# Kernel tuning notes

Measured on AMD Instinct MI355X. Metric: run time of the kernel, lower is better.

The kernel has to match this reference:

```python
"""One layer of a hybrid bidirectional encoder trunk, applied to two request groups with shared weights.

Inputs:  x_prompt (BATCH, SEQ, D_MODEL), x_sample (DEC_BATCH, DEC_SEQ, D_MODEL), per-layer weights stacked on a leading DEPTH axis.
Outputs: (y_prompt (BATCH, SEQ, D_MODEL), y_sample (DEC_BATCH, DEC_SEQ, D_MODEL)).

Layer: h = RMSNorm_pre(x); one combined projection h @ w_in gives q/k/v/SiLU-gate for mixer A (dilated sliding-window
attention, 3 (window, dilation) head groups, ALiBi, groups combined by softmax denominators), q/k/v/SiLU-gate for mixer B
(2-D neighbourhood attention over a GRID_W-wide token grid with learned 2-D relative bias) and two per-channel merge gates.
Each branch output is multiplied by its SiLU gate, projected to D_MODEL, merged by sigmoid gates, projected once more,
post-RMSNormed and added to the residual.
"""
import math
import jax, jax.numpy as jnp
from jax import lax
import numpy as np

D_MODEL = 1024
BATCH = 16
SEQ = 2048
DEPTH = 1
DEC_BATCH = 32
DEC_SEQ = 2048

HEAD_DIM = 64
DIL_PATTERNS = ((128, 1), (512, 4), (2048, 16))
N_GROUPS_A = 3
HEADS_PER_GROUP_A = 6
N_HEADS_A = N_GROUPS_A * HEADS_PER_GROUP_A
WIDTH_A = N_HEADS_A * HEAD_DIM
DA_QBLOCK = 64
N_HEADS_B = 14
WIDTH_B = N_HEADS_B * HEAD_DIM
GRID_W = 64
NA_KH = 8
NA_KW = 16
NA_QCB = 16
IN_COLS = 4 * WIDTH_A + 4 * WIDTH_B + 2 * D_MODEL
SPLIT_POINTS = (WIDTH_A, 2 * WIDTH_A, 3 * WIDTH_A, 4 * WIDTH_A,
                4 * WIDTH_A + WIDTH_B, 4 * WIDTH_A + 2 * WIDTH_B, 4 * WIDTH_A + 3 * WIDTH_B, 4 * WIDTH_A + 4 * WIDTH_B,
                4 * WIDTH_A + 4 * WIDTH_B + D_MODEL)
RMS_EPS = 1e-6
NEG_INF = -1e30


def rms_norm(x, g):
    xf = x.astype(jnp.float32)
    y = xf * lax.rsqrt(jnp.mean(xf * xf, axis=-1, keepdims=True) + RMS_EPS)
    return (y * g.astype(jnp.float32)).astype(x.dtype)


def alibi_slopes():
    return jnp.asarray((2.0 ** (-8.0 * np.arange(1, N_HEADS_A + 1) / N_HEADS_A)).astype(np.float32))


def dilated_window_attention(q, k, v, window, dilation, slopes):
    """Bidirectional dilated sliding window: query t attends t + j*dilation, |j| <= (window/2)/dilation.
    q, k, v: (b, t, h, e); slopes: (h,). Returns outputs (b, t, h, e) and log-denominators (b, t, h)."""
    b, t, h, e = q.shape
    d = dilation
    L = t // d
    half = (window // 2) // d
    qblk = math.gcd(L, DA_QBLOCK)
    nb = L // qblk
    kl = qblk + 2 * half
    qs = q.reshape(b, nb, qblk, d, h, e)
    pad = ((0, 0), (half, half), (0, 0), (0, 0), (0, 0))
    kp = jnp.pad(k.reshape(b, L, d, h, e), pad)
    vp = jnp.pad(v.reshape(b, L, d, h, e), pad)
    kidx = np.arange(nb)[:, None] * qblk + np.arange(kl)[None, :]
    kb = kp[:, kidx]
    vb = vp[:, kidx]
    s = jnp.einsum('bnqrhe,bnkrhe->bnrhqk', qs, kb, preferred_element_type=jnp.float32) * (e ** -0.5)
    off = np.arange(kl)[None, :] - half - np.arange(qblk)[:, None]
    kpos = kidx - half
    valid = (np.abs(off) <= half)[None] & ((kpos >= 0) & (kpos < L))[:, None, :]
    dist = (np.abs(off) * d).astype(np.float32)
    s = s - slopes[:, None, None] * dist
    s = jnp.where(valid[None, :, None, None], s, NEG_INF)
    lse = jax.nn.logsumexp(s, axis=-1)
    p = jnp.exp(s - lse[..., None])
    o = jnp.einsum('bnrhqk,bnkrhe->bnqrhe', p.astype(v.dtype), vb).reshape(b, t, h, e)
    lse = lse.transpose(0, 1, 4, 2, 3).reshape(b, t, h)
    return o, lse


def neighbourhood_attention(q, k, v, rpb):
    """2-D neighbourhood attention on a (ROWS, GRID_W) grid; window min(NA_KH, ROWS) x NA_KW clamped inside the grid.
    q, k, v: (b, t, h, e); rpb: (h, 2*NA_KH-1, 2*NA_KW-1). Returns (b, t, h, e)."""
    b, t, h, e = q.shape
    rows = t // GRID_W
    kh = min(NA_KH, rows)
    kw = NA_KW
    slab = NA_QCB + kw
    ncb = GRID_W // NA_QCB
    r = np.arange(rows)
    rs = np.clip(r - kh // 2, 0, rows - kh)
    key_rows = rs[:, None] + np.arange(kh)[None, :]
    c0 = np.arange(ncb) * NA_QCB
    s0 = np.clip(c0 - kw // 2, 0, GRID_W - slab)
    key_cols = s0[:, None] + np.arange(slab)[None, :]
    nk = kh * slab
    idx = (key_rows[:, None, :, None] * GRID_W + key_cols[None, :, None, :]).reshape(rows, ncb, nk)
    qcol = c0[:, None] + np.arange(NA_QCB)[None, :]
    cs = np.clip(qcol - kw // 2, 0, GRID_W - kw)
    col_valid = (key_cols[:, None, :] >= cs[:, :, None]) & (key_cols[:, None, :] < cs[:, :, None] + kw)
    valid = np.broadcast_to(col_valid[:, :, None, :], (ncb, NA_QCB, kh, slab)).reshape(ncb, NA_QCB, nk)
    dr = key_rows - r[:, None] + NA_KH - 1
    dc = np.clip(key_cols[:, None, :] - qcol[:, :, None], -(kw - 1), kw - 1) + kw - 1
    bias = rpb[:, dr[:, None, None, :, None], dc[None, :, :, None, :]]
    bias = bias.astype(jnp.float32).reshape(h, rows, ncb, NA_QCB, nk).transpose(1, 2, 0, 3, 4)
    qb = q.reshape(b, rows, ncb, NA_QCB, h, e)
    kb = k[:, idx]
    vb = v[:, idx]
    s = jnp.einsum('brcqhe,brckhe->brchqk', qb, kb, preferred_element_type=jnp.float32) * (e ** -0.5)
    s = s + bias[None]
    s = jnp.where(valid[None, None, :, None, :, :], s, NEG_INF)
    p = jax.nn.softmax(s, axis=-1)
    return jnp.einsum('brchqk,brckhe->brcqhe', p.astype(v.dtype), vb).reshape(b, t, h, e)


def encoder_layer(x, norm_pre, w_in, b_gate, rpb, w_proj_a, w_proj_b, w_out, norm_post):
    b, t, _ = x.shape
    hn = rms_norm(x, norm_pre)
    proj = hn @ w_in
    qa, ka, va, za, qb, kb, vb, zb, ga, gb = jnp.split(proj, SPLIT_POINTS, axis=-1)
    qa = qa.reshape(b, t, N_HEADS_A, HEAD_DIM)
    ka = ka.reshape(b, t, N_HEADS_A, HEAD_DIM)
    va = va.reshape(b, t, N_HEADS_A, HEAD_DIM)
    slopes = alibi_slopes()
    outs, lses = [], []
    for g, (window, dilation) in enumerate(DIL_PATTERNS):
        sl = slice(g * HEADS_PER_GROUP_A, (g + 1) * HEADS_PER_GROUP_A)
        o, lse = dilated_window_attention(qa[:, :, sl], ka[:, :, sl], va[:, :, sl], window, dilation,
                                          slopes[g::N_GROUPS_A])
        outs.append(o)
        lses.append(lse)
    alpha = jax.nn.softmax(jnp.stack(lses, axis=0), axis=0)
    oa = jnp.concatenate([o * alpha[g][..., None].astype(o.dtype) for g, o in enumerate(outs)], axis=2)
    ya = (oa.reshape(b, t, WIDTH_A) * jax.nn.silu(za)) @ w_proj_a
    ob = neighbourhood_attention(qb.reshape(b, t, N_HEADS_B, HEAD_DIM), kb.reshape(b, t, N_HEADS_B, HEAD_DIM),
                                 vb.reshape(b, t, N_HEADS_B, HEAD_DIM), rpb)
    yb = (ob.reshape(b, t, WIDTH_B) * jax.nn.silu(zb)) @ w_proj_b
    merged = jax.nn.sigmoid(ga + b_gate[0]) * ya + jax.nn.sigmoid(gb + b_gate[1]) * yb
    out = merged @ w_out
    return x + rms_norm(out, norm_post)


def setup_inputs(seed: int = 0) -> dict:
    key = jax.random.key(seed)
    ks = jax.random.split(key, 10)
    f32 = jnp.float32
    return {
        "x_prompt": jax.random.normal(ks[0], (BATCH, SEQ, D_MODEL), f32),
        "x_sample": jax.random.normal(ks[1], (DEC_BATCH, DEC_SEQ, D_MODEL), f32),
        "norm_pre": 1.0 + 0.1 * jax.random.normal(ks[2], (DEPTH, D_MODEL), f32),
        "w_in": jax.random.normal(ks[3], (DEPTH, D_MODEL, IN_COLS), f32) * D_MODEL ** -0.5,
        "b_gate": 0.1 * jax.random.normal(ks[4], (DEPTH, 2, D_MODEL), f32),
        "rpb": 0.1 * jax.random.normal(ks[5], (DEPTH, N_HEADS_B, 2 * NA_KH - 1, 2 * NA_KW - 1), f32),
        "w_proj_a": jax.random.normal(ks[6], (DEPTH, WIDTH_A, D_MODEL), f32) * WIDTH_A ** -0.5,
        "w_proj_b": jax.random.normal(ks[7], (DEPTH, WIDTH_B, D_MODEL), f32) * WIDTH_B ** -0.5,
        "w_out": jax.random.normal(ks[8], (DEPTH, D_MODEL, D_MODEL), f32) * D_MODEL ** -0.5,
        "norm_post": 1.0 + 0.1 * jax.random.normal(ks[9], (DEPTH, D_MODEL), f32),
    }


def reference(x_prompt, x_sample, norm_pre, w_in, b_gate, rpb, w_proj_a, w_proj_b, w_out, norm_post):
    y_prompt = x_prompt
    y_sample = x_sample
    for l in range(DEPTH):
        y_prompt = encoder_layer(y_prompt, norm_pre[l], w_in[l], b_gate[l], rpb[l], w_proj_a[l], w_proj_b[l],
                                 w_out[l], norm_post[l])
        y_sample = encoder_layer(y_sample, norm_pre[l], w_in[l], b_gate[l], rpb[l], w_proj_a[l], w_proj_b[l],
                                 w_out[l], norm_post[l])
    return (y_prompt, y_sample)
```

## Files before the change

kernel.hip:

```cpp
#include <hip/hip_runtime.h>
#include <hip/hip_cooperative_groups.h>
#include <cstdio>
#include <cstdint>
namespace cg = cooperative_groups;

constexpr int DM = 1024, SEQ = 2048, NSEQ = 48, MTOT = NSEQ * SEQ;
constexpr int SLAB_SEQ = 16, MS = SLAB_SEQ * SEQ, NSLAB = NSEQ / SLAB_SEQ;
constexpr int WA = 1152, WB = 896, INC = 10240, GW = WA + WB;
constexpr int C_QA = 0, C_KA = 1152, C_VA = 2304, C_ZA = 3456, C_QB = 4608, C_KB = 5504, C_VB = 6400, C_ZB = 7296, C_GA = 8192, C_GB = 9216;
constexpr int NHA = 18, NHB = 14;
constexpr float LOG2E = 1.4426950408889634f;
constexpr float QSCALE = 0.125f * LOG2E;
constexpr float RMS_EPS = 1e-6f;

namespace pg8 {
#define PG8_LAS __attribute__((address_space(3)))
typedef unsigned short bf16_t;
typedef short bf16x8 __attribute__((ext_vector_type(8)));
typedef float f32x4 __attribute__((ext_vector_type(4)));
typedef unsigned u32x4 __attribute__((ext_vector_type(4)));
constexpr int BM = 256, BK = 64, HALF = 128, HTB = HALF * BK * 2, STAGE_BYTES = 8 * HTB, NXCD = 8, WGM = 8;

__host__ __device__ __forceinline__ int lds_byte(int r, int c) { const int st = (r >> 4) * 2 + (c >> 5), rr = r & 15, cc = c & 31, ob = rr * 64 + cc * 2; return st * 1024 + (ob ^ (((ob >> 9) & 1) << 5)); }
__host__ __device__ __forceinline__ void stage_rc(int b, int& R, int& C) { const int st = b / 1024, sb = b % 1024, swz = sb ^ (((sb >> 9) & 1) << 5); R = (st >> 1) * 16 + swz / 64; C = (st & 1) * 32 + (swz % 64) / 2; }
__host__ __device__ __forceinline__ int perm32(int rho) { const int n = rho >> 4, i = rho & 15; return 8 * (i >> 2) + 4 * n + (i & 3); }

struct Unit { int pm, pn; };
struct Gemm { const bf16_t* A; const bf16_t* Bt; int M, N, K; };

struct StaticOrder {
    int nM, nN, nwg, G, c;
    __host__ __device__ void init(int M, int N, int G_, int c_) { nM = M / BM; nN = N / BM; nwg = nM * nN; G = G_; c = c_; }
    __host__ __device__ bool next(int i, Unit& u) const {
        const long L = (long)i * G + c; if (L >= nwg) return false;
        int wgid = (int)L; { const int q = nwg / NXCD, r = nwg % NXCD, xcd = wgid % NXCD, off = wgid / NXCD; wgid = (xcd < r ? xcd * (q + 1) : r * (q + 1) + (xcd - r) * q) + off; }
        const int nig = WGM * nN, gid = wgid / nig, fm = gid * WGM, gsz = (nM - fm) < WGM ? (nM - fm) : WGM;
        u.pm = fm + ((wgid % nig) % gsz); u.pn = (wgid % nig) / gsz; return true;
    }
};

__device__ __forceinline__ unsigned cvt_pk_bf16(float lo, float hi) { unsigned r; asm volatile("v_cvt_pk_bf16_f32 %0, %1, %2" : "=v"(r) : "v"(lo), "v"(hi)); return r; }
__device__ __forceinline__ float bf_lo(unsigned u) { return __uint_as_float(u << 16); }
__device__ __forceinline__ float bf_hi(unsigned u) { return __uint_as_float(u & 0xffff0000u); }
__device__ __forceinline__ float sigmoidf_(float x) { return __builtin_amdgcn_rcpf(1.0f + __builtin_amdgcn_exp2f(-x * LOG2E)); }

struct EpiProj {
    static constexpr bool PERM = true, HOOK = false; static constexpr int HOOK_T = -1;
    bf16_t* O; const float* bgate;
    __device__ __forceinline__ void mid(f32x4 (&acc)[2][2][4][2], const Unit& u, int wr, int wc, int fr, int fq) const {}
    __device__ __forceinline__ void operator()(const f32x4 (&acc)[2][2][4][2], const Unit& u, int wr, int wc, int fr, int fq) const {
        const int row0 = u.pm * BM + wr * 64 + fr; const int col0 = u.pn * BM + wc * 32 + 8 * fq;
        const bool gate = u.pn >= 32;
        f32x4 bv[2][2];
#pragma unroll
        for (int bj = 0; bj < 2; ++bj)
#pragma unroll
            for (int n = 0; n < 2; ++n) bv[bj][n] = gate ? *(const f32x4*)(bgate + (col0 - C_GA) + bj * HALF + 4 * n) : (f32x4){0.f, 0.f, 0.f, 0.f};
#pragma unroll
        for (int ai = 0; ai < 2; ++ai)
#pragma unroll
            for (int m = 0; m < 4; ++m) { bf16_t* rowp = O + (size_t)(row0 + ai * HALF + m * 16) * INC + col0;
#pragma unroll
                for (int bj = 0; bj < 2; ++bj) { f32x4 v0 = acc[ai][bj][m][0], v1 = acc[ai][bj][m][1];
                    if (gate) { v0 = v0 + bv[bj][0]; v1 = v1 + bv[bj][1];
#pragma unroll
                        for (int e = 0; e < 4; ++e) { v0[e] = sigmoidf_(v0[e]); v1[e] = sigmoidf_(v1[e]); } }
                    u32x4 w; w.x = cvt_pk_bf16(v0[0], v0[1]); w.y = cvt_pk_bf16(v0[2], v0[3]); w.z = cvt_pk_bf16(v1[0], v1[1]); w.w = cvt_pk_bf16(v1[2], v1[3]);
                    *(u32x4*)(rowp + bj * HALF) = w; } }
    }
};
struct EpiGate {
    static constexpr bool PERM = true, HOOK = true; static constexpr int HOOK_T = WA / BK;
    const bf16_t* P; bf16_t* O;
    __device__ __forceinline__ void mid(f32x4 (&acc)[2][2][4][2], const Unit& u, int wr, int wc, int fr, int fq) const {
        int z = 0; asm volatile("" : "+v"(z));
        const unsigned off0 = (unsigned)(((u.pm * BM + wr * 64 + fr + z) * INC + u.pn * BM + wc * 32 + 8 * fq) * 2);
        const char* pb = (const char*)P;
#pragma unroll
        for (int ai = 0; ai < 2; ++ai)
#pragma unroll
            for (int m = 0; m < 4; ++m) { const unsigned off = off0 + (unsigned)((ai * HALF + m * 16) * INC * 2);
#pragma unroll
                for (int bj = 0; bj < 2; ++bj) {
                    const u32x4 a = *(const u32x4*)(pb + off + (C_GA + bj * HALF) * 2), b = *(const u32x4*)(pb + off + (C_GB + bj * HALF) * 2);
                    f32x4 r0, r1;
                    r0[0] = bf_lo(a.x) * __builtin_amdgcn_rcpf(bf_lo(b.x)); r0[1] = bf_hi(a.x) * __builtin_amdgcn_rcpf(bf_hi(b.x));
                    r0[2] = bf_lo(a.y) * __builtin_amdgcn_rcpf(bf_lo(b.y)); r0[3] = bf_hi(a.y) * __builtin_amdgcn_rcpf(bf_hi(b.y));
                    r1[0] = bf_lo(a.z) * __builtin_amdgcn_rcpf(bf_lo(b.z)); r1[1] = bf_hi(a.z) * __builtin_amdgcn_rcpf(bf_hi(b.z));
                    r1[2] = bf_lo(a.w) * __builtin_amdgcn_rcpf(bf_lo(b.w)); r1[3] = bf_hi(a.w) * __builtin_amdgcn_rcpf(bf_hi(b.w));
                    acc[ai][bj][m][0] = acc[ai][bj][m][0] * r0; acc[ai][bj][m][1] = acc[ai][bj][m][1] * r1; }
                asm volatile("" ::: "memory"); }
    }
    __device__ __forceinline__ void operator()(const f32x4 (&acc)[2][2][4][2], const Unit& u, int wr, int wc, int fr, int fq) const {
        const int row0 = u.pm * BM + wr * 64 + fr; const int col0 = u.pn * BM + wc * 32 + 8 * fq;
#pragma unroll
        for (int ai = 0; ai < 2; ++ai)
#pragma unroll
            for (int m = 0; m < 4; ++m) { const size_t row = (size_t)(row0 + ai * HALF + m * 16); const bf16_t* gp = P + row * INC + C_GB + col0; bf16_t* op = O + row * DM + col0;
#pragma unroll
                for (int bj = 0; bj < 2; ++bj) { const u32x4 b = *(const u32x4*)(gp + bj * HALF);
                    const f32x4 v0 = acc[ai][bj][m][0], v1 = acc[ai][bj][m][1];
                    u32x4 w; w.x = cvt_pk_bf16(v0[0] * bf_lo(b.x), v0[1] * bf_hi(b.x)); w.y = cvt_pk_bf16(v0[2] * bf_lo(b.y), v0[3] * bf_hi(b.y));
                    w.z = cvt_pk_bf16(v1[0] * bf_lo(b.z), v1[1] * bf_hi(b.z)); w.w = cvt_pk_bf16(v1[2] * bf_lo(b.w), v1[3] * bf_hi(b.w));
                    *(u32x4*)(op + bj * HALF) = w; } }
    }
};
struct EpiOut {
    static constexpr bool PERM = true, HOOK = false; static constexpr int HOOK_T = -1;
    float* T; float* ss;
    __device__ __forceinline__ void mid(f32x4 (&acc)[2][2][4][2], const Unit& u, int wr, int wc, int fr, int fq) const {}
    __device__ __forceinline__ void operator()(const f32x4 (&acc)[2][2][4][2], const Unit& u, int wr, int wc, int fr, int fq) const {
        const int row0 = u.pm * BM + wr * 64 + fr; const int col0 = u.pn * BM + wc * 32 + 8 * fq;
#pragma unroll
        for (int ai = 0; ai < 2; ++ai)
#pragma unroll
            for (int m = 0; m < 4; ++m) { const size_t row = (size_t)(row0 + ai * HALF + m * 16); float* op = T + row * DM + col0; float s = 0.f;
#pragma unroll
                for (int bj = 0; bj < 2; ++bj) { const f32x4 v0 = acc[ai][bj][m][0], v1 = acc[ai][bj][m][1];
                    s += (v0[0] * v0[0] + v0[1] * v0[1]) + (v0[2] * v0[2] + v0[3] * v0[3]) + (v1[0] * v1[0] + v1[1] * v1[1]) + (v1[2] * v1[2] + v1[3] * v1[3]);
                    *(f32x4*)(op + bj * HALF) = v0; *(f32x4*)(op + bj * HALF + 4) = v1; }
                s += __shfl_xor(s, 16); s += __shfl_xor(s, 32);
                if (fq == 0) atomicAdd(ss + row, s); }
    }
};

template <class Epi, class Sched, bool ALIGN_EPI = true>
__device__ __forceinline__ void gemm_phase(PG8_LAS unsigned char* lds, const Gemm g, const Sched& S, const Epi& E) {
    int tid = threadIdx.x; asm volatile("" : "+v"(tid));
    const int wid = __builtin_amdgcn_readfirstlane(tid >> 6), lane = tid & 63, wr = wid >> 2, wc = wid & 3, fr = lane & 15, fq = lane >> 4;
    const int K = g.K, nt = K / BK;
    unsigned voffA[2], voffB[2];
#pragma unroll
    for (int i = 0; i < 2; ++i) { int R, C; stage_rc(tid * 16 + i * 8192, R, C); const int Rb = Epi::PERM ? ((R & ~31) + perm32(R & 31)) : R;
        voffA[i] = (unsigned)(R * K + C) * 2u; voffB[i] = (unsigned)(Rb * K + C) * 2u; }
    const size_t kstep = (size_t)(BK * 2);
    const size_t hstep = (size_t)HALF * K * 2;
    const size_t tstep = 2 * hstep;
    const unsigned ldsw = (unsigned)wid * 1024u;
    const int aoff = lds_byte(wr * 64 + fr, fq * 8), boff = lds_byte(wc * 32 + fr, fq * 8);
#define PG8_SA(b, h) (((b) * 2 + (h)) * HTB)
#define PG8_SB(b, h) ((4 + (b) * 2 + (h)) * HTB)
#define PG8_STAGE(bufoff, gbase, voff) do { _Pragma("unroll") for (int _i = 0; _i < 2; ++_i) \
        __builtin_amdgcn_global_load_lds((const unsigned*)((const char*)(gbase) + (voff)[_i]), (PG8_LAS unsigned*)(lds + (bufoff) + ldsw + _i * 8192), 16, 0, 0); } while (0)
#define PG8_LDA(dst, b, h) do { _Pragma("unroll") for (int m = 0; m < 4; ++m) _Pragma("unroll") for (int k = 0; k < 2; ++k) dst[m][k] = *(const PG8_LAS bf16x8*)(lds + PG8_SA(b, h) + aoff + m * 2048 + k * 1024); } while (0)
#define PG8_LDB(dst, b, h) do { _Pragma("unroll") for (int n = 0; n < 2; ++n) _Pragma("unroll") for (int k = 0; k < 2; ++k) dst[n][k] = *(const PG8_LAS bf16x8*)(lds + PG8_SB(b, h) + boff + n * 2048 + k * 1024); } while (0)
#define PG8_MMA(ai, bj, At, Bt) do { __builtin_amdgcn_s_setprio(1); _Pragma("unroll") for (int m = 0; m < 4; ++m) _Pragma("unroll") for (int n = 0; n < 2; ++n) _Pragma("unroll") for (int k = 0; k < 2; ++k) \
        acc[ai][bj][m][n] = __builtin_amdgcn_mfma_f32_16x16x32_bf16(Bt[n][k], At[m][k], acc[ai][bj][m][n], 0, 0, 0); __builtin_amdgcn_s_setprio(0); } while (0)
#define PG8_WAIT_V(n) asm volatile("s_waitcnt vmcnt(" #n ")" ::: "memory")
#define PG8_WAIT_L(n) asm volatile("s_waitcnt lgkmcnt(" #n ")" ::: "memory")
#define PG8_BAR __builtin_amdgcn_s_barrier()
#define PG8_SCHED __builtin_amdgcn_sched_barrier(0)
    Unit cur, nxt; int ui = 0;
    if (!S.next(0, cur)) return;
    f32x4 acc[2][2][4][2];
#pragma unroll
    for (int a = 0; a < 2; ++a)
#pragma unroll
        for (int b = 0; b < 2; ++b)
#pragma unroll
            for (int m = 0; m < 4; ++m)
#pragma unroll
                for (int n = 0; n < 2; ++n) acc[a][b][m][n] = (f32x4){0.f, 0.f, 0.f, 0.f};
    bf16x8 At[4][2], B0[2][2], B1[2][2];
    const char* cA = (const char*)g.A + (size_t)cur.pm * tstep; const char* cB = (const char*)g.Bt + (size_t)cur.pn * tstep;
    PG8_STAGE(PG8_SB(0, 0), cB, voffB); PG8_STAGE(PG8_SB(0, 1), cB + hstep, voffB); PG8_STAGE(PG8_SA(0, 0), cA, voffA); PG8_STAGE(PG8_SA(0, 1), cA + hstep, voffA);
    if (wr == 1) PG8_BAR;
    PG8_WAIT_V(2); PG8_BAR;
    PG8_STAGE(PG8_SB(1, 0), cB + kstep, voffB); PG8_STAGE(PG8_SA(1, 0), cA + kstep, voffA); PG8_STAGE(PG8_SB(1, 1), cB + hstep + kstep, voffB);
    PG8_WAIT_V(6); PG8_BAR;
    for (;;) {
        const bool has_next = S.next(ui + 1, nxt);
        const char* nA = has_next ? (const char*)g.A + (size_t)nxt.pm * tstep : cA; const char* nB = has_next ? (const char*)g.Bt + (size_t)nxt.pn * tstep : cB;
        for (int t = 0; t < nt; t += 2) {
            const bool last = (t == nt - 2);
            const char* a1 = cA + (size_t)(t + 1) * kstep;
            const char* a2 = last ? nA : cA + (size_t)(t + 2) * kstep; const char* b2 = last ? nB : cB + (size_t)(t + 2) * kstep;
            const char* a3 = a2 + kstep; const char* b3 = b2 + kstep;
            if constexpr (Epi::HOOK) { if (t == Epi::HOOK_T) { E.mid(acc, cur, wr, wc, fr, fq); PG8_WAIT_V(0); PG8_SCHED; } }
            PG8_LDB(B0, 0, 0); PG8_LDB(B1, 0, 1); PG8_SCHED; PG8_LDA(At, 0, 0); PG8_STAGE(PG8_SA(1, 1), a1 + hstep, voffA);
            PG8_WAIT_V(8); PG8_WAIT_L(0); PG8_BAR; PG8_MMA(0, 0, At, B0); PG8_MMA(0, 1, At, B1); PG8_BAR; PG8_SCHED;
            PG8_LDA(At, 0, 1); PG8_STAGE(PG8_SB(0, 0), b2, voffB); PG8_STAGE(PG8_SB(0, 1), b2 + hstep, voffB); PG8_STAGE(PG8_SA(0, 0), a2, voffA);
            PG8_WAIT_V(8); PG8_WAIT_L(0); PG8_BAR; PG8_MMA(1, 0, At, B0); PG8_MMA(1, 1, At, B1); PG8_BAR; PG8_SCHED;
            PG8_LDB(B0, 1, 0); PG8_LDB(B1, 1, 1); PG8_SCHED; PG8_LDA(At, 1, 0); PG8_STAGE(PG8_SA(0, 1), a2 + hstep, voffA);
            PG8_WAIT_V(8); PG8_WAIT_L(0); PG8_BAR; PG8_MMA(0, 0, At, B0); PG8_MMA(0, 1, At, B1); PG8_BAR; PG8_SCHED;
            PG8_LDA(At, 1, 1); PG8_STAGE(PG8_SB(1, 0), b3, voffB); PG8_STAGE(PG8_SB(1, 1), b3 + hstep, voffB); PG8_STAGE(PG8_SA(1, 0), a3, voffA);
            PG8_WAIT_V(8); PG8_WAIT_L(0); PG8_BAR; PG8_MMA(1, 0, At, B0); PG8_MMA(1, 1, At, B1); PG8_BAR; PG8_SCHED;
        }
        if constexpr (ALIGN_EPI) { if (wr == 0) PG8_BAR; }
        E(acc, cur, wr, wc, fr, fq);
        if (!has_next) break;
#pragma unroll
        for (int a = 0; a < 2; ++a)
#pragma unroll
            for (int b = 0; b < 2; ++b)
#pragma unroll
                for (int m = 0; m < 4; ++m)
#pragma unroll
                    for (int n = 0; n < 2; ++n) acc[a][b][m][n] = (f32x4){0.f, 0.f, 0.f, 0.f};
        cur = nxt; cA = nA; cB = nB; ++ui;
        if constexpr (ALIGN_EPI) { if (wr == 1) PG8_BAR; }
    }
    PG8_WAIT_V(0);
    if constexpr (!ALIGN_EPI) { if (wr == 0) PG8_BAR; }
    PG8_BAR;
#undef PG8_SA
#undef PG8_SB
#undef PG8_STAGE
#undef PG8_LDA
#undef PG8_LDB
#undef PG8_MMA
#undef PG8_WAIT_V
#undef PG8_WAIT_L
#undef PG8_BAR
#undef PG8_SCHED
}
}

constexpr int NWAVES = 8, NTHR = NWAVES * 64;
constexpr size_t MiB = 1u << 20;
constexpr size_t WS_CTL = 0, CTL_ZERO_BYTES = 1 * MiB;
constexpr size_t WS_WIN = 2 * MiB, WS_WAB = 22 * MiB, WS_WOUT = 26 * MiB, WS_SS = 28 * MiB, WS_LSE = 29 * MiB;
constexpr size_t WS_XN = 32 * MiB, WS_PROJ = 96 * MiB, WS_G = 736 * MiB, WS_MG = 864 * MiB, WS_END = 928 * MiB;
static_assert(WS_XN + (size_t)MS * DM * 2 <= WS_PROJ && WS_PROJ + (size_t)MS * INC * 2 <= WS_G && WS_G + (size_t)MS * GW * 2 <= WS_MG && WS_MG + (size_t)MS * DM * 2 <= WS_END, "d_ws map");
static_assert(WS_LSE + (size_t)MS * NHA * 4 <= WS_XN, "lse map");
constexpr int LDS_BYTES = 147456;

#define LAS __attribute__((address_space(3)))
typedef unsigned short bf16;
typedef unsigned v4u __attribute__((ext_vector_type(4)));
typedef float f32x4 __attribute__((ext_vector_type(4)));
#define LDS_WAIT() asm volatile("s_waitcnt lgkmcnt(0)" ::: "memory")
__device__ __forceinline__ unsigned f2bf(float f) { unsigned u = __builtin_bit_cast(unsigned, f); return (u + 0x7fffu + ((u >> 16) & 1u)) >> 16; }
__device__ __forceinline__ unsigned pk2(float lo, float hi) { return f2bf(lo) | (f2bf(hi) << 16); }
__device__ __forceinline__ float bflo(unsigned u) { return __uint_as_float(u << 16); }
__device__ __forceinline__ float bfhi(unsigned u) { return __uint_as_float(u & 0xffff0000u); }
__device__ __forceinline__ float wave_sum(float v) {
#pragma unroll
    for (int o = 1; o < 64; o <<= 1) v += __shfl_xor(v, o);
    return v;
}

__device__ __forceinline__ void p0_transpose_item(const float* W, int K, int N, bf16* WT, int ldt, int koff, bool win, LAS float* scr, int item, int lane) {
    const int nblk = N / 32, kb = item / nblk, nb = item % nblk, k0 = 64 * kb, n0 = 32 * nb;
    const float sc = (win && ((n0 < C_KA) || (n0 >= C_QB && n0 < C_KB))) ? QSCALE : 1.0f;
#pragma unroll 8
    for (int i = 0; i < 32; ++i) { const int kk = 2 * i + (lane >> 5); scr[kk * 33 + (lane & 31)] = W[(size_t)(k0 + kk) * N + n0 + (lane & 31)] * sc; }
    LDS_WAIT(); asm volatile("" ::: "memory");
    const int c = lane & 7;
#pragma unroll
    for (int j = 0; j < 4; ++j) { const int n = (lane >> 3) + 8 * j; const LAS float* s = scr + (8 * c) * 33 + n;
        v4u o; o.x = pk2(s[0 * 33], s[1 * 33]); o.y = pk2(s[2 * 33], s[3 * 33]); o.z = pk2(s[4 * 33], s[5 * 33]); o.w = pk2(s[6 * 33], s[7 * 33]);
        *(v4u*)(WT + (size_t)(n0 + n) * ldt + koff + k0 + 8 * c) = o; }
    LDS_WAIT(); asm volatile("" ::: "memory");
}
__device__ __forceinline__ void rms_row_to_bf16(const float* xrow, const float* g, bf16* orow, int lane) {
    const f32x4* xr = (const f32x4*)xrow + lane; const f32x4* gr = (const f32x4*)g + lane;
    f32x4 v[4]; float s = 0.f;
#pragma unroll
    for (int j = 0; j < 4; ++j) { v[j] = xr[64 * j]; s += (v[j].x * v[j].x + v[j].y * v[j].y) + (v[j].z * v[j].z + v[j].w * v[j].w); }
    const float rstd = 1.f / sqrtf(wave_sum(s) * (1.f / DM) + RMS_EPS);
    unsigned long long* o8 = (unsigned long long*)orow + lane;
#pragma unroll
    for (int j = 0; j < 4; ++j) { const f32x4 gg = gr[64 * j];
        o8[64 * j] = (unsigned long long)pk2(v[j].x * rstd * gg.x, v[j].y * rstd * gg.y) | ((unsigned long long)pk2(v[j].z * rstd * gg.z, v[j].w * rstd * gg.w) << 32); }
}

__device__ __forceinline__ void ld_row64(const bf16* p, float (&f)[64]) {
#pragma unroll
    for (int c = 0; c < 8; ++c) { const v4u w = *(const v4u*)(p + 8 * c);
        f[8 * c + 0] = bflo(w.x); f[8 * c + 1] = bfhi(w.x); f[8 * c + 2] = bflo(w.y); f[8 * c + 3] = bfhi(w.y);
        f[8 * c + 4] = bflo(w.z); f[8 * c + 5] = bfhi(w.z); f[8 * c + 6] = bflo(w.w); f[8 * c + 7] = bfhi(w.w); }
}
__device__ __forceinline__ float dot_row64(const bf16* p, const float (&q)[64]) {
    float s0 = 0.f, s1 = 0.f;
#pragma unroll
    for (int c = 0; c < 8; ++c) { const v4u w = *(const v4u*)(p + 8 * c);
        s0 += q[8 * c + 0] * bflo(w.x); s1 += q[8 * c + 1] * bfhi(w.x); s0 += q[8 * c + 2] * bflo(w.y); s1 += q[8 * c + 3] * bfhi(w.y);
        s0 += q[8 * c + 4] * bflo(w.z); s1 += q[8 * c + 5] * bfhi(w.z); s0 += q[8 * c + 6] * bflo(w.w); s1 += q[8 * c + 7] * bfhi(w.w); }
    return s0 + s1;
}
__device__ __forceinline__ void axpy_row64(const bf16* p, float a, float (&o)[64]) {
#pragma unroll
    for (int c = 0; c < 8; ++c) { const v4u w = *(const v4u*)(p + 8 * c);
        o[8 * c + 0] += a * bflo(w.x); o[8 * c + 1] += a * bfhi(w.x); o[8 * c + 2] += a * bflo(w.y); o[8 * c + 3] += a * bfhi(w.y);
        o[8 * c + 4] += a * bflo(w.z); o[8 * c + 5] += a * bfhi(w.z); o[8 * c + 6] += a * bflo(w.w); o[8 * c + 7] += a * bfhi(w.w); }
}
__device__ __forceinline__ float siluf_(float x) { return x * __builtin_amdgcn_rcpf(1.0f + __builtin_amdgcn_exp2f(-x * LOG2E)); }

__device__ __forceinline__ void naive_attn_a(const bf16* P, bf16* G, float* LSE, long gtid, long nthr) {
    for (long idx = gtid; idx < (long)MS * NHA; idx += nthr) {
        const int hA = (int)(idx / MS), row = (int)(idx % MS), g = hA / 6, j = hA % 6;
        const int d = (g == 0) ? 1 : (g == 1 ? 4 : 16), L = SEQ / d;
        const int sb = row / SEQ, t = row % SEQ, mq = t / d, r = t % d;
        const float slope = exp2f(-8.0f * (float)(g + 3 * j + 1) / 18.0f) * LOG2E * (float)d;
        float q[64], o[64];
        ld_row64(P + (size_t)row * INC + C_QA + hA * 64, q);
#pragma unroll
        for (int e = 0; e < 64; ++e) o[e] = 0.f;
        float m = -1e30f, l = 0.f;
        const int lo = mq - 64 < 0 ? 0 : mq - 64, hi = mq + 64 > L - 1 ? L - 1 : mq + 64;
        for (int mk = lo; mk <= hi; ++mk) {
            const size_t krow = (size_t)(sb * SEQ + mk * d + r);
            const int off = mk > mq ? mk - mq : mq - mk;
            const float s = dot_row64(P + krow * INC + C_KA + hA * 64, q) - slope * (float)off;
            const float mn = fmaxf(m, s), cr = __builtin_amdgcn_exp2f(m - mn), p = __builtin_amdgcn_exp2f(s - mn);
            l = l * cr + p; m = mn;
#pragma unroll
            for (int e = 0; e < 64; ++e) o[e] *= cr;
            axpy_row64(P + krow * INC + C_VA + hA * 64, p, o);
        }
        const float rl = 1.0f / l;
        bf16* op = G + (size_t)row * GW + hA * 64;
#pragma unroll
        for (int c = 0; c < 8; ++c) { v4u w; w.x = pk2(o[8 * c] * rl, o[8 * c + 1] * rl); w.y = pk2(o[8 * c + 2] * rl, o[8 * c + 3] * rl); w.z = pk2(o[8 * c + 4] * rl, o[8 * c + 5] * rl); w.w = pk2(o[8 * c + 6] * rl, o[8 * c + 7] * rl); *(v4u*)(op + 8 * c) = w; }
        LSE[(size_t)row * NHA + hA] = m + log2f(l);
    }
}
__device__ __forceinline__ void naive_attn_b(const bf16* P, bf16* G, const float* rpb, long gtid, long nthr) {
    for (long idx = gtid; idx < (long)MS * NHB; idx += nthr) {
        const int h = (int)(idx / MS), row = (int)(idx % MS);
        const int sb = row / SEQ, t = row % SEQ, r = t / 64, c = t % 64;
        const int rs = r - 4 < 0 ? 0 : (r - 4 > 24 ? 24 : r - 4), cs = c - 8 < 0 ? 0 : (c - 8 > 48 ? 48 : c - 8);
        float q[64], o[64];
        ld_row64(P + (size_t)row * INC + C_QB + h * 64, q);
#pragma unroll
        for (int e = 0; e < 64; ++e) o[e] = 0.f;
        float m = -1e30f, l = 0.f;
        for (int kk = 0; kk < 128; ++kk) {
            const int kr = rs + (kk >> 4), kc = cs + (kk & 15);
            const size_t krow = (size_t)(sb * SEQ + kr * 64 + kc);
            const float bias = rpb[(h * 15 + (kr - r + 7)) * 31 + (kc - c + 15)] * LOG2E;
            const float s = dot_row64(P + krow * INC + C_KB + h * 64, q) + bias;
            const float mn = fmaxf(m, s), cr = __builtin_amdgcn_exp2f(m - mn), p = __builtin_amdgcn_exp2f(s - mn);
            l = l * cr + p; m = mn;
#pragma unroll
            for (int e = 0; e < 64; ++e) o[e] *= cr;
            axpy_row64(P + krow * INC + C_VB + h * 64, p, o);
        }
        const float rl = 1.0f / l;
        float z[64]; ld_row64(P + (size_t)row * INC + C_ZB + h * 64, z);
        bf16* op = G + (size_t)row * GW + WA + h * 64;
#pragma unroll
        for (int cc = 0; cc < 8; ++cc) { v4u w;
            w.x = pk2(o[8 * cc] * rl * siluf_(z[8 * cc]), o[8 * cc + 1] * rl * siluf_(z[8 * cc + 1])); w.y = pk2(o[8 * cc + 2] * rl * siluf_(z[8 * cc + 2]), o[8 * cc + 3] * rl * siluf_(z[8 * cc + 3]));
            w.z = pk2(o[8 * cc + 4] * rl * siluf_(z[8 * cc + 4]), o[8 * cc + 5] * rl * siluf_(z[8 * cc + 5])); w.w = pk2(o[8 * cc + 6] * rl * siluf_(z[8 * cc + 6]), o[8 * cc + 7] * rl * siluf_(z[8 * cc + 7]));
            *(v4u*)(op + 8 * cc) = w; }
    }
}
__device__ __forceinline__ void combine_a(const bf16* P, bf16* G, const float* LSE, long gtid, long nthr) {
    for (long idx = gtid; idx < (long)MS * NHA * 8; idx += nthr) {
        const int c8 = (int)(idx & 7), hA = (int)((idx >> 3) % NHA), row = (int)((idx >> 3) / NHA), j = hA % 6;
        const float l0 = LSE[(size_t)row * NHA + j], l1 = LSE[(size_t)row * NHA + 6 + j], l2 = LSE[(size_t)row * NHA + 12 + j], lm = fmaxf(l0, fmaxf(l1, l2));
        const float e0 = __builtin_amdgcn_exp2f(l0 - lm), e1 = __builtin_amdgcn_exp2f(l1 - lm), e2 = __builtin_amdgcn_exp2f(l2 - lm);
        const float mine = hA < 6 ? e0 : (hA < 12 ? e1 : e2), alpha = mine / (e0 + e1 + e2);
        bf16* gp = G + (size_t)row * GW + hA * 64 + c8 * 8; const v4u o = *(const v4u*)gp, z = *(const v4u*)(P + (size_t)row * INC + C_ZA + hA * 64 + c8 * 8);
        v4u w; w.x = pk2(bflo(o.x) * alpha * siluf_(bflo(z.x)), bfhi(o.x) * alpha * siluf_(bfhi(z.x))); w.y = pk2(bflo(o.y) * alpha * siluf_(bflo(z.y)), bfhi(o.y) * alpha * siluf_(bfhi(z.y)));
        w.z = pk2(bflo(o.z) * alpha * siluf_(bflo(z.z)), bfhi(o.z) * alpha * siluf_(bfhi(z.z))); w.w = pk2(bflo(o.w) * alpha * siluf_(bflo(z.w)), bfhi(o.w) * alpha * siluf_(bfhi(z.w)));
        *(v4u*)gp = w;
    }
}


typedef short bf16x8v __attribute__((ext_vector_type(8)));
typedef float f32x16 __attribute__((ext_vector_type(16)));
typedef short s16x4 __attribute__((ext_vector_type(4)));
constexpr int ATT_VSLOT = 0, ATT_RPB = 65536, ATT_LSE = ATT_RPB + 26112, ATT_ITEM = ATT_LSE + 6144;
constexpr int NA_UNITS = SLAB_SEQ * 6 * 4;
constexpr int NB_ITEMS = SLAB_SEQ * NHB * 8;
__device__ __forceinline__ s16x4 vtr(LAS const char* p) { return __builtin_bit_cast(s16x4, __builtin_amdgcn_ds_read_tr16_b64_v4i16((LAS s16x4*)p)); }
__device__ __forceinline__ unsigned cvtpk(float lo, float hi) { unsigned r; asm volatile("v_cvt_pk_bf16_f32 %0, %1, %2" : "=v"(r) : "v"(lo), "v"(hi)); return r; }
__device__ __forceinline__ int clampi(int v, int lo, int hi) { return v < lo ? lo : (v > hi ? hi : v); }

__device__ __forceinline__ f32x16 qk_tile(const bf16x8v (&kf)[4], const bf16x8v (&qf)[4]) {
    f32x16 sT;
#pragma unroll
    for (int e = 0; e < 16; ++e) sT[e] = 0.f;
#pragma unroll
    for (int s4 = 0; s4 < 4; ++s4) sT = __builtin_amdgcn_mfma_f32_32x32x16_bf16(kf[s4], qf[s4], sT, 0, 0, 0);
    return sT;
}
__device__ __forceinline__ void softmax_pv(f32x16& sT, f32x16 (&oT)[2], float& m, float& l, LAS const char* vtrb) {
    float tm = fmaxf(fmaxf(sT[0], sT[1]), fmaxf(sT[2], sT[3]));
#pragma unroll
    for (int e = 4; e < 16; e += 4) tm = fmaxf(tm, fmaxf(fmaxf(sT[e], sT[e + 1]), fmaxf(sT[e + 2], sT[e + 3])));
    tm = fmaxf(tm, __shfl_xor(tm, 32));
    const float mn = fmaxf(m, tm), cr = __builtin_amdgcn_exp2f(m - mn); m = mn;
    float ps = 0.f;
#pragma unroll
    for (int e = 0; e < 16; ++e) { sT[e] = __builtin_amdgcn_exp2f(sT[e] - mn); ps += sT[e]; }
    l = l * cr + ps;
#pragma unroll
    for (int e = 0; e < 16; ++e) { oT[0][e] *= cr; oT[1][e] *= cr; }
    bf16x8v pf[2];
#pragma unroll
    for (int s2 = 0; s2 < 2; ++s2) { v4u w; w.x = cvtpk(sT[8 * s2 + 0], sT[8 * s2 + 1]); w.y = cvtpk(sT[8 * s2 + 2], sT[8 * s2 + 3]); w.z = cvtpk(sT[8 * s2 + 4], sT[8 * s2 + 5]); w.w = cvtpk(sT[8 * s2 + 6], sT[8 * s2 + 7]); pf[s2] = __builtin_bit_cast(bf16x8v, w); }
#pragma unroll
    for (int dt = 0; dt < 2; ++dt)
#pragma unroll
        for (int s2 = 0; s2 < 2; ++s2) { const s16x4 lo = vtr(vtrb + dt * 2048 + s2 * 1024), hi = vtr(vtrb + dt * 2048 + s2 * 1024 + 512);
            const bf16x8v vf = (bf16x8v){lo[0], lo[1], lo[2], lo[3], hi[0], hi[1], hi[2], hi[3]};
            oT[dt] = __builtin_amdgcn_mfma_f32_32x32x16_bf16(vf, pf[s2], oT[dt], 0, 0, 0); }
}
#define ATT_VWRITE(slot, vc) do { _Pragma("unroll") for (int i_ = 0; i_ < 4; ++i_) { const int idx_ = i_ * 64 + lane, key_ = idx_ >> 3, cc_ = idx_ & 7; \
        *(LAS v4u*)((slot) + (cc_ >> 2) * 2048 + key_ * 64 + (cc_ & 3) * 16) = vc[i_]; } } while (0)

__device__ __forceinline__ void attn_a_wave_unit(const bf16* P, bf16* G, LAS float* lseT, LAS char* vslots, int sb, int j, int c, int wu, int lane) {
    const int g = wu >> 4, u = wu & 15, dsh = 2 * g, d = 1 << dsh, Lq = SEQ >> dsh;
    const int r = u & (d - 1), n = u >> dsh, m0 = (512 >> dsh) * c + 32 * n, hA = g * 6 + j;
    const float slope_d = __builtin_amdgcn_exp2f(-8.0f * (float)(g + 3 * j + 1) / 18.0f) * LOG2E * (float)d;
    const int r32 = lane & 31, hi = lane >> 5;
    const size_t seqrow = (size_t)sb * SEQ;
    const int tq = (m0 + r32) * d + r;
    const bf16* qp = P + (seqrow + tq) * INC + C_QA + hA * 64 + 8 * hi;
    bf16x8v qf[4];
#pragma unroll
    for (int s4 = 0; s4 < 4; ++s4) qf[s4] = *(const bf16x8v*)(qp + 16 * s4);
    const bf16* kbase = P + seqrow * INC + C_KA + hA * 64 + 8 * hi; const bf16* vbase = P + seqrow * INC + C_VA + hA * 64;
    f32x16 oT[2];
#pragma unroll
    for (int e = 0; e < 16; ++e) { oT[0][e] = 0.f; oT[1][e] = 0.f; }
    float m = -1e30f, l = 0.f;
    bf16x8v kfn[4]; v4u vcn[4];
#define A_ISSUE(kt) do { const int mk_ = clampi(m0 - 64 + 32 * (kt) + r32, 0, Lq - 1); const bf16* kp_ = kbase + (size_t)(mk_ * d + r) * INC; \
        _Pragma("unroll") for (int s4 = 0; s4 < 4; ++s4) kfn[s4] = *(const bf16x8v*)(kp_ + 16 * s4); \
        _Pragma("unroll") for (int i_ = 0; i_ < 4; ++i_) { const int idx_ = i_ * 64 + lane, key_ = idx_ >> 3, cc_ = idx_ & 7; const int mv_ = clampi(m0 - 64 + 32 * (kt) + key_, 0, Lq - 1); \
            vcn[i_] = *(const v4u*)(vbase + (size_t)(mv_ * d + r) * INC + cc_ * 8); } } while (0)
    A_ISSUE(0);
    LAS const char* vtr0 = vslots + ((lane >> 4) & 1) * 32 + (lane & 3) * 8 + (4 * hi + ((lane & 15) >> 2)) * 64;
    for (int kt = 0; kt < 5; ++kt) {
        bf16x8v kf[4]; v4u vc[4];
#pragma unroll
        for (int s4 = 0; s4 < 4; ++s4) { kf[s4] = kfn[s4]; vc[s4] = vcn[s4]; }
        if (kt < 4) A_ISSUE(kt + 1);
        LAS char* slot = vslots + (kt & 1) * 4096;
        ATT_VWRITE(slot, vc);
        f32x16 sT = qk_tile(kf, qf);
        const int ob = 32 * kt - 64 - r32 + 4 * hi, mb = m0 - 64 + 32 * kt + 4 * hi;
#pragma unroll
        for (int e = 0; e < 16; ++e) { const int ko = (e & 3) + 8 * (e >> 2), off = ob + ko, mk = mb + ko, ao = off < 0 ? -off : off;
            const bool valid = (ao <= 64) && (mk >= 0) && (mk < Lq);
            sT[e] = valid ? sT[e] - slope_d * (float)ao : -1e30f; }
        softmax_pv(sT, oT, m, l, vtr0 + (kt & 1) * 4096);
    }
#undef A_ISSUE
    const float lt = l + __shfl_xor(l, 32), inv = 1.0f / lt;
    bf16* op = G + (seqrow + tq) * GW + hA * 64 + 4 * hi;
#pragma unroll
    for (int dt = 0; dt < 2; ++dt)
#pragma unroll
        for (int g4 = 0; g4 < 4; ++g4) { unsigned long long w = (unsigned long long)cvtpk(oT[dt][4 * g4] * inv, oT[dt][4 * g4 + 1] * inv) | ((unsigned long long)cvtpk(oT[dt][4 * g4 + 2] * inv, oT[dt][4 * g4 + 3] * inv) << 32);
            *(unsigned long long*)(op + 32 * dt + 8 * g4) = w; }
    if (hi == 0) lseT[(tq - 512 * c) * 3 + g] = m + __builtin_amdgcn_logf(lt);
}
__device__ __forceinline__ void attn_b_wave_unit(const bf16* P, bf16* G, LAS const float* rpbL, LAS char* vslots, int sb, int h, int rp, int cb, int lane) {
    const int r32 = lane & 31, hi = lane >> 5;
    const int r0 = 2 * rp, qr = r0 + (r32 >> 4), qc = 16 * cb + (r32 & 15);
    const int rs_q = clampi(qr - 4, 0, 24), cs_q = clampi(qc - 8, 0, 48);
    const int rsA = clampi(r0 - 4, 0, 24), rsB = clampi(r0 - 3, 0, 24), nk = rsB - rsA + 8, s0 = clampi(16 * cb - 8, 0, 32);
    const size_t seqrow = (size_t)sb * SEQ;
    const int tq = qr * 64 + qc;
    const bf16* qp = P + (seqrow + tq) * INC + C_QB + h * 64 + 8 * hi;
    bf16x8v qf[4];
#pragma unroll
    for (int s4 = 0; s4 < 4; ++s4) qf[s4] = *(const bf16x8v*)(qp + 16 * s4);
    const bf16* kbase = P + (seqrow + s0) * INC + C_KB + h * 64 + 8 * hi; const bf16* vbase = P + (seqrow + s0) * INC + C_VB + h * 64;
    f32x16 oT[2];
#pragma unroll
    for (int e = 0; e < 16; ++e) { oT[0][e] = 0.f; oT[1][e] = 0.f; }
    float m = -1e30f, l = 0.f;
    bf16x8v kfn[4]; v4u vcn[4];
#define B_ISSUE(kt) do { const bf16* kp_ = kbase + (size_t)((rsA + (kt)) * 64 + r32) * INC; \
        _Pragma("unroll") for (int s4 = 0; s4 < 4; ++s4) kfn[s4] = *(const bf16x8v*)(kp_ + 16 * s4); \
        _Pragma("unroll") for (int i_ = 0; i_ < 4; ++i_) { const int idx_ = i_ * 64 + lane, key_ = idx_ >> 3, cc_ = idx_ & 7; \
            vcn[i_] = *(const v4u*)(vbase + (size_t)((rsA + (kt)) * 64 + key_) * INC + cc_ * 8); } } while (0)
    B_ISSUE(0);
    LAS const char* vtr0 = vslots + ((lane >> 4) & 1) * 32 + (lane & 3) * 8 + (4 * hi + ((lane & 15) >> 2)) * 64;
    for (int kt = 0; kt < nk; ++kt) {
        bf16x8v kf[4]; v4u vc[4];
#pragma unroll
        for (int s4 = 0; s4 < 4; ++s4) { kf[s4] = kfn[s4]; vc[s4] = vcn[s4]; }
        if (kt + 1 < nk) B_ISSUE(kt + 1);
        LAS char* slot = vslots + (kt & 1) * 4096;
        ATT_VWRITE(slot, vc);
        f32x16 sT = qk_tile(kf, qf);
        const int kr = rsA + kt; const bool rowv = (kr >= rs_q) && (kr < rs_q + 8);
        LAS const float* brow = rpbL + (h * 15 + (kr - qr + 7)) * 31;
#pragma unroll
        for (int e = 0; e < 16; ++e) { const int kc = s0 + 4 * hi + (e & 3) + 8 * (e >> 2);
            const bool valid = rowv && (kc >= cs_q) && (kc < cs_q + 16);
            const float bias = brow[clampi(kc - qc, -15, 15) + 15];
            sT[e] = valid ? sT[e] + bias : -1e30f; }
        softmax_pv(sT, oT, m, l, vtr0 + (kt & 1) * 4096);
    }
#undef B_ISSUE
    const float lt = l + __shfl_xor(l, 32), inv = 1.0f / lt;
    const bf16* zp = P + (seqrow + tq) * INC + C_ZB + h * 64 + 4 * hi;
    bf16* op = G + (seqrow + tq) * GW + WA + h * 64 + 4 * hi;
#pragma unroll
    for (int dt = 0; dt < 2; ++dt)
#pragma unroll
        for (int g4 = 0; g4 < 4; ++g4) { const unsigned long long z = *(const unsigned long long*)(zp + 32 * dt + 8 * g4); const unsigned zl = (unsigned)z, zh = (unsigned)(z >> 32);
            unsigned long long w = (unsigned long long)cvtpk(oT[dt][4 * g4] * inv * siluf_(bflo(zl)), oT[dt][4 * g4 + 1] * inv * siluf_(bfhi(zl))) |
                                   ((unsigned long long)cvtpk(oT[dt][4 * g4 + 2] * inv * siluf_(bflo(zh)), oT[dt][4 * g4 + 3] * inv * siluf_(bfhi(zh))) << 32);
            *(unsigned long long*)(op + 32 * dt + 8 * g4) = w; }
}
__device__ __forceinline__ void mixer_phase(LAS unsigned char* L, const bf16* P, bf16* G, const float* rpb, unsigned* ctr, int tid) {
    const int lane = tid & 63, wave = __builtin_amdgcn_readfirstlane(tid >> 6);
    LAS float* rpbL = (LAS float*)(L + ATT_RPB); LAS float* lseT = (LAS float*)(L + ATT_LSE); volatile LAS int* itemw = (volatile LAS int*)(L + ATT_ITEM);
    LAS char* vslots = (LAS char*)(L + ATT_VSLOT + wave * 8192);
    for (int i = tid; i < NHB * 15 * 31; i += NTHR) rpbL[i] = rpb[i] * LOG2E;
    for (;;) {
        __syncthreads();
        if (tid == 0) *itemw = (int)atomicAdd(ctr, 1u);
        __syncthreads();
        const int item = __builtin_amdgcn_readfirstlane(*itemw);
        if (item >= NA_UNITS + NB_ITEMS) break;
        if (item < NA_UNITS) {
            const int sb = item / 24, j = (item / 4) % 6, c = item & 3;
            for (int i = 0; i < 6; ++i) attn_a_wave_unit(P, G, lseT, vslots, sb, j, c, wave + 8 * i, lane);
            __syncthreads();
            const size_t row0 = (size_t)sb * SEQ + 512 * c;
            for (int e = tid; e < 512 * 24; e += NTHR) {
                const int tok = e / 24, rem = e - tok * 24, g = rem >> 3, c8 = rem & 7, hA = g * 6 + j;
                const float l0 = lseT[tok * 3], l1 = lseT[tok * 3 + 1], l2 = lseT[tok * 3 + 2], lm = fmaxf(l0, fmaxf(l1, l2));
                const float e0 = __builtin_amdgcn_exp2f(l0 - lm), e1 = __builtin_amdgcn_exp2f(l1 - lm), e2 = __builtin_amdgcn_exp2f(l2 - lm);
                const float alpha = (g == 0 ? e0 : (g == 1 ? e1 : e2)) / (e0 + e1 + e2);
                bf16* gp = G + (row0 + tok) * GW + hA * 64 + c8 * 8; const v4u o = *(const v4u*)gp, z = *(const v4u*)(P + (row0 + tok) * INC + C_ZA + hA * 64 + c8 * 8);
                v4u w; w.x = pk2(bflo(o.x) * alpha * siluf_(bflo(z.x)), bfhi(o.x) * alpha * siluf_(bfhi(z.x))); w.y = pk2(bflo(o.y) * alpha * siluf_(bflo(z.y)), bfhi(o.y) * alpha * siluf_(bfhi(z.y)));
                w.z = pk2(bflo(o.z) * alpha * siluf_(bflo(z.z)), bfhi(o.z) * alpha * siluf_(bfhi(z.z))); w.w = pk2(bflo(o.w) * alpha * siluf_(bflo(z.w)), bfhi(o.w) * alpha * siluf_(bfhi(z.w)));
                *(v4u*)gp = w;
            }
        } else {
            const int it = item - NA_UNITS, sb = it / (NHB * 8), h = (it >> 3) % NHB, pr = it & 7;
            attn_b_wave_unit(P, G, rpbL, vslots, sb, h, 2 * pr + (wave >> 2), wave & 3, lane);
        }
    }
}


#define XB_TMO      128
#define XB_XCNT(j)  (256  + 64 * (j))
#define XB_XSUB(j)  (1280 + 64 * (j))
#define XB_XGEN(j)  (2304 + 64 * (j))
#define XB_TOP      3328
#define XB_TOPGEN   3392
#define XCD_BAR_WORDS 3456
#define XB_SPIN_CAP (1u << 18)
__device__ __forceinline__ unsigned xb_ld(unsigned* p)              { return __hip_atomic_load(p, __ATOMIC_RELAXED, __HIP_MEMORY_SCOPE_AGENT); }
__device__ __forceinline__ unsigned xb_add(unsigned* p, unsigned v) { return __hip_atomic_fetch_add(p, v, __ATOMIC_RELAXED, __HIP_MEMORY_SCOPE_AGENT); }
__device__ __forceinline__ unsigned xb_xcc_id() { return (unsigned)__builtin_amdgcn_s_getreg((3 << 11) | 20) & 0xFu; }
#define XB_SPIN(cond, bar) do { unsigned _sp = 0; while (cond) { __builtin_amdgcn_s_sleep(1); \
    if ((++_sp & 255u) == 0u) { if (xb_ld(&(bar)[XB_TMO])) break; if (_sp > XB_SPIN_CAP) { atomicAdd(&(bar)[XB_TMO], 1u); break; } } } } while (0)
struct XcdBarrier { unsigned* bar; unsigned x; volatile LAS unsigned* st; };
__device__ __forceinline__ XcdBarrier xcd_barrier_post(unsigned* bar, volatile LAS unsigned* st) {
    XcdBarrier b; b.bar = bar; b.x = xb_xcc_id(); b.st = st;
    if (threadIdx.x == 0) (void)xb_add(&bar[XB_XCNT(b.x)], 1u);
    return b;
}
__device__ __forceinline__ void xcd_barrier_complete(unsigned* bar, unsigned x, unsigned& nloc, unsigned& nx) {
    const unsigned G = gridDim.x * gridDim.y * gridDim.z;
    unsigned sum, cnt, mine, sp = 0u;
    for (;;) {
        sum = 0u; cnt = 0u; mine = 0u;
#pragma unroll
        for (unsigned j = 0; j < 16; ++j) { const unsigned c = xb_ld(&bar[XB_XCNT(j)]); sum += c; cnt += (c > 0u) ? 1u : 0u; mine = (j == x) ? c : mine; }
        if (sum == G) break;
        __builtin_amdgcn_s_sleep(1);
        if ((++sp & 255u) == 0u) { if (xb_ld(&bar[XB_TMO])) break; if (sp > XB_SPIN_CAP) { atomicAdd(&bar[XB_TMO], 1u); break; } }
    }
    nloc = mine > 0u ? mine : 1u; nx = cnt > 0u ? cnt : 1u;
}
__device__ __forceinline__ void xcd_barrier(const XcdBarrier& b) {
    asm volatile("s_waitcnt vmcnt(0)" ::: "memory");
    __syncthreads();
    if (threadIdx.x == 0) {
        unsigned* bar = b.bar;
        __builtin_amdgcn_s_waitcnt(0);
        unsigned nloc = b.st[0], nx = b.st[1];
        if (nloc == 0u) { xcd_barrier_complete(bar, b.x, nloc, nx); b.st[0] = nloc; b.st[1] = nx; }
        const unsigned old = xb_add(&bar[XB_XSUB(b.x)], 1u);
        const unsigned gen = old / nloc;
        if (old + 1u == (gen + 1u) * nloc) {
            __builtin_amdgcn_fence(__ATOMIC_RELEASE, "agent");
            asm volatile("s_waitcnt vmcnt(0)" ::: "memory");
            const unsigned og = xb_add(&bar[XB_TOP], 1u);
            const unsigned tg = og / nx;
            if (og + 1u == (tg + 1u) * nx) xb_add(&bar[XB_TOPGEN], 1u);
            else XB_SPIN(xb_ld(&bar[XB_TOPGEN]) == tg, bar);
            __builtin_amdgcn_fence(__ATOMIC_ACQUIRE, "agent");
            xb_add(&bar[XB_XGEN(b.x)], 1u);
            asm volatile("s_waitcnt vmcnt(0)" ::: "memory");
        } else {
            XB_SPIN(xb_ld(&bar[XB_XGEN(b.x)]) == gen, bar);
            __builtin_amdgcn_fence(__ATOMIC_ACQUIRE, "agent");
            asm volatile("s_waitcnt vmcnt(0)" ::: "memory");
        }
    }
    __syncthreads();
}

struct Args { const float* in[10]; float* out; unsigned char* ws; };
__global__ void __launch_bounds__(NTHR, 2) fwd_megakernel(Args args) {
    extern __shared__ __attribute__((aligned(16))) unsigned char lds[];
    cg::grid_group grid = cg::this_grid();
    LAS unsigned char* L = (LAS unsigned char*)lds;
    volatile LAS unsigned* MISC = (volatile LAS unsigned*)(L + LDS_BYTES - 64);
    if (threadIdx.x < 16) MISC[threadIdx.x] = 0u;
    __syncthreads();
    XcdBarrier xbar = xcd_barrier_post((unsigned*)(args.ws + WS_CTL) + 4096, MISC + 8);
#define GRID_BAR() xcd_barrier(xbar)
    const int G = gridDim.x, bx = blockIdx.x;
    const int NGW = G * NWAVES; const long nthr = (long)G * NTHR;
#define PHASE_IDS() int tid = threadIdx.x; asm volatile("" : "+v"(tid)); const int lane = tid & 63, wave = __builtin_amdgcn_readfirstlane(tid >> 6), gw = bx * NWAVES + wave; const long gtid = (long)bx * NTHR + tid; (void)lane; (void)gw; (void)gtid
    unsigned char* ws = args.ws;
    const float *xp = args.in[0], *xs = args.in[1], *norm_pre = args.in[2], *w_in = args.in[3], *b_gate = args.in[4], *rpb = args.in[5], *w_pa = args.in[6], *w_pb = args.in[7], *w_out = args.in[8], *norm_post = args.in[9];
    bf16* WIN = (bf16*)(ws + WS_WIN); bf16* WAB = (bf16*)(ws + WS_WAB); bf16* WOUT = (bf16*)(ws + WS_WOUT);
    float* SS = (float*)(ws + WS_SS); float* LSE = (float*)(ws + WS_LSE); unsigned* CTR = (unsigned*)(ws + WS_CTL);
    bf16* XN = (bf16*)(ws + WS_XN); bf16* PROJ = (bf16*)(ws + WS_PROJ); bf16* GB_ = (bf16*)(ws + WS_G); bf16* MG = (bf16*)(ws + WS_MG);

    {
        PHASE_IDS();
        LAS float* scr = (LAS float*)(L + wave * 16384);
        constexpr int I_IN = (DM / 64) * (INC / 32), I_A = (WA / 64) * (DM / 32), I_B = (WB / 64) * (DM / 32), I_O = (DM / 64) * (DM / 32);
        for (int it = gw; it < I_IN + I_A + I_B + I_O; it += NGW) {
            int r = it;
            if (r < I_IN) { p0_transpose_item(w_in, DM, INC, WIN, DM, 0, true, scr, r, lane); continue; } r -= I_IN;
            if (r < I_A) { p0_transpose_item(w_pa, WA, DM, WAB, GW, 0, false, scr, r, lane); continue; } r -= I_A;
            if (r < I_B) { p0_transpose_item(w_pb, WB, DM, WAB, GW, WA, false, scr, r, lane); continue; } r -= I_B;
            p0_transpose_item(w_out, DM, DM, WOUT, DM, 0, false, scr, r, lane);
        }
        for (long i = gtid; i < MTOT; i += nthr) SS[i] = 0.f;
        if (gtid < 64) CTR[gtid] = 0u;
    }
    for (int s = 0; s < NSLAB; ++s) {
        const float* xsl = (s == 0) ? xp : xs + (size_t)(s - 1) * MS * DM;
        float* osl = args.out + (size_t)s * MS * DM;
        float* sssl = SS + (size_t)s * MS;
        const bf16 *XNp = XN, *WINp = WIN, *WABp = WAB, *WOUTp = WOUT, *MGp = MG; bf16* Gp = GB_;
        asm volatile("" : "+s"(XNp), "+s"(WINp), "+s"(WABp), "+s"(WOUTp), "+s"(MGp), "+s"(Gp));
        { PHASE_IDS(); for (int m = gw; m < MS; m += NGW) rms_row_to_bf16(xsl + (size_t)m * DM, norm_pre, XN + (size_t)m * DM, lane); }
        if (s == 0) grid.sync(); else GRID_BAR();
        { pg8::Gemm g{XNp, WINp, MS, INC, DM}; pg8::StaticOrder S; S.init(MS, INC, G, bx); pg8::EpiProj E{PROJ, b_gate};
          pg8::gemm_phase<pg8::EpiProj, pg8::StaticOrder>(L, g, S, E); }
        GRID_BAR();
#ifdef NAIVE_MIXERS
        { PHASE_IDS(); naive_attn_a(PROJ, GB_, LSE, gtid, nthr); }
        { PHASE_IDS(); naive_attn_b(PROJ, GB_, rpb, gtid, nthr); }
        GRID_BAR();
        { PHASE_IDS(); combine_a(PROJ, GB_, LSE, gtid, nthr); }
#else
        { PHASE_IDS(); mixer_phase(L, PROJ, GB_, rpb, CTR + s, tid); }
#endif
        GRID_BAR();
        { pg8::Gemm g{Gp, WABp, MS, DM, GW}; pg8::StaticOrder S; S.init(MS, DM, G, bx); pg8::EpiGate E{PROJ, MG};
          pg8::gemm_phase<pg8::EpiGate, pg8::StaticOrder>(L, g, S, E); }
        GRID_BAR();
        { pg8::Gemm g{MGp, WOUTp, MS, DM, DM}; pg8::StaticOrder S; S.init(MS, DM, G, bx); pg8::EpiOut E{osl, sssl};
          pg8::gemm_phase<pg8::EpiOut, pg8::StaticOrder>(L, g, S, E); }
        GRID_BAR();
        { PHASE_IDS();
        for (int m = gw; m < MS; m += NGW) {
            const float rstd = 1.f / sqrtf(sssl[m] * (1.f / DM) + RMS_EPS);
            const f32x4* xr = (const f32x4*)(xsl + (size_t)m * DM) + lane; f32x4* tr = (f32x4*)(osl + (size_t)m * DM) + lane; const f32x4* gr = (const f32x4*)norm_post + lane;
#pragma unroll
            for (int j = 0; j < 4; ++j) { const f32x4 t = tr[64 * j], x = xr[64 * j], gg = gr[64 * j]; tr[64 * j] = x + t * rstd * gg; }
        } }
    }
}

extern "C" void kernel_launch(void* const* d_in, const int* in_sizes, int n_in, void* d_out, int out_size, void* d_ws, size_t ws_size, hipStream_t stream) {
    static int grid = 0;
    if (grid == 0) {
        if (n_in != 10 || out_size != MTOT * DM || ws_size < WS_END) { fprintf(stderr, "kernel_launch: bad shapes: n_in %d out %d ws %zu (need %zu)\n", n_in, out_size, ws_size, (size_t)WS_END); grid = -1; return; }
        int dev = 0, cus = 0, per_cu = 0;
        hipGetDevice(&dev); hipDeviceGetAttribute(&cus, hipDeviceAttributeMultiprocessorCount, dev);
        if (hipFuncSetAttribute((const void*)fwd_megakernel, hipFuncAttributeMaxDynamicSharedMemorySize, LDS_BYTES) != hipSuccess) { fprintf(stderr, "kernel_launch: hipFuncSetAttribute failed\n"); grid = -1; return; }
        hipOccupancyMaxActiveBlocksPerMultiprocessor(&per_cu, (const void*)fwd_megakernel, NTHR, LDS_BYTES);
        if (per_cu < 1) { fprintf(stderr, "kernel_launch: occupancy query says %d blocks per CU\n", per_cu); per_cu = 1; }
        (void)hipGetLastError();
        grid = cus;
    }
    if (grid < 0) return;
    if (hipMemsetAsync((char*)d_ws + WS_CTL, 0, 65536, stream) != hipSuccess) { fprintf(stderr, "kernel_launch: memset failed\n"); return; }
    Args a{};
    for (int i = 0; i < 10; ++i) a.in[i] = (const float*)d_in[i];
    a.out = (float*)d_out; a.ws = (unsigned char*)d_ws;
    void* kargs[] = {&a};
    hipError_t e = hipLaunchCooperativeKernel((const void*)fwd_megakernel, dim3(grid), dim3(NTHR), kargs, LDS_BYTES, stream);
    if (e != hipSuccess) fprintf(stderr, "cooperative launch failed: %s (grid %d)\n", hipGetErrorString(e), grid);
}
```

Measured before the change: 4.353 ms.

## Store projection output head-major and pad attention loads, barriers and softmax

The input-projection epilogue now writes q/k/v/z columns in a head-major layout (one contiguous 64-wide slab per head) and the gate columns to a separate 2048-pitch region. The gate GEMM and mixer kernels are updated to read from these layouts. Contiguous per-head layout is meant to make the strided key/value gathers in the attention mixers cheaper than the old 10240-element row pitch. The change also triple-buffers the attention K/V loads, adds column masking and permlane32 swaps to the softmax, batches loads in the mixer-A combine loop, pads the relative-bias table, removes the naive fallback path, and makes thread-id and barrier-leader computation scalar/cheaper. Together these touch many parts of the kernel and raise the risk of layout mismatches.

```diff
diff --git a/kernel.hip b/kernel.hip
--- a/kernel.hip
+++ b/kernel.hip
@@ -9,6 +9,8 @@
 constexpr int WA = 1152, WB = 896, INC = 10240, GW = WA + WB;
 constexpr int C_QA = 0, C_KA = 1152, C_VA = 2304, C_ZA = 3456, C_QB = 4608, C_KB = 5504, C_VB = 6400, C_ZB = 7296, C_GA = 8192, C_GB = 9216;
 constexpr int NHA = 18, NHB = 14;
+constexpr int H_QA = 0, H_KA = 18, H_VA = 36, H_ZA = 54, H_QB = 72, H_KB = 86, H_VB = 100, H_ZB = 114, GPITCH = 2048;
+constexpr size_t PG_OFF = (size_t)128 * MS * 64;
 constexpr float LOG2E = 1.4426950408889634f;
 constexpr float QSCALE = 0.125f * LOG2E;
 constexpr float RMS_EPS = 1e-6f;
@@ -59,14 +61,18 @@
 #pragma unroll
         for (int ai = 0; ai < 2; ++ai)
 #pragma unroll
-            for (int m = 0; m < 4; ++m) { bf16_t* rowp = O + (size_t)(row0 + ai * HALF + m * 16) * INC + col0;
+            for (int m = 0; m < 4; ++m) { const int row = row0 + ai * HALF + m * 16;
 #pragma unroll
                 for (int bj = 0; bj < 2; ++bj) { f32x4 v0 = acc[ai][bj][m][0], v1 = acc[ai][bj][m][1];
+                    const int c = col0 + bj * HALF;
+                    bf16_t* dst;
                     if (gate) { v0 = v0 + bv[bj][0]; v1 = v1 + bv[bj][1];
 #pragma unroll
-                        for (int e = 0; e < 4; ++e) { v0[e] = sigmoidf_(v0[e]); v1[e] = sigmoidf_(v1[e]); } }
+                        for (int e = 0; e < 4; ++e) { v0[e] = sigmoidf_(v0[e]); v1[e] = sigmoidf_(v1[e]); }
+                        dst = O + PG_OFF + (size_t)row * GPITCH + (c - C_GA); }
+                    else dst = O + ((size_t)(c >> 6) * MS + row) * 64 + (c & 63);
                     u32x4 w; w.x = cvt_pk_bf16(v0[0], v0[1]); w.y = cvt_pk_bf16(v0[2], v0[3]); w.z = cvt_pk_bf16(v1[0], v1[1]); w.w = cvt_pk_bf16(v1[2], v1[3]);
-                    *(u32x4*)(rowp + bj * HALF) = w; } }
+                    *(u32x4*)dst = w; } }
     }
 };
 struct EpiGate {
@@ -74,15 +80,15 @@
     const bf16_t* P; bf16_t* O;
     __device__ __forceinline__ void mid(f32x4 (&acc)[2][2][4][2], const Unit& u, int wr, int wc, int fr, int fq) const {
         int z = 0; asm volatile("" : "+v"(z));
-        const unsigned off0 = (unsigned)(((u.pm * BM + wr * 64 + fr + z) * INC + u.pn * BM + wc * 32 + 8 * fq) * 2);
-        const char* pb = (const char*)P;
+        const unsigned off0 = (unsigned)(((u.pm * BM + wr * 64 + fr + z) * GPITCH + u.pn * BM + wc * 32 + 8 * fq) * 2);
+        const char* pb = (const char*)(P + PG_OFF);
 #pragma unroll
         for (int ai = 0; ai < 2; ++ai)
 #pragma unroll
-            for (int m = 0; m < 4; ++m) { const unsigned off = off0 + (unsigned)((ai * HALF + m * 16) * INC * 2);
+            for (int m = 0; m < 4; ++m) { const unsigned off = off0 + (unsigned)((ai * HALF + m * 16) * GPITCH * 2);
 #pragma unroll
                 for (int bj = 0; bj < 2; ++bj) {
-                    const u32x4 a = *(const u32x4*)(pb + off + (C_GA + bj * HALF) * 2), b = *(const u32x4*)(pb + off + (C_GB + bj * HALF) * 2);
+                    const u32x4 a = *(const u32x4*)(pb + off + (bj * HALF) * 2), b = *(const u32x4*)(pb + off + (DM + bj * HALF) * 2);
                     f32x4 r0, r1;
                     r0[0] = bf_lo(a.x) * __builtin_amdgcn_rcpf(bf_lo(b.x)); r0[1] = bf_hi(a.x) * __builtin_amdgcn_rcpf(bf_hi(b.x));
                     r0[2] = bf_lo(a.y) * __builtin_amdgcn_rcpf(bf_lo(b.y)); r0[3] = bf_hi(a.y) * __builtin_amdgcn_rcpf(bf_hi(b.y));
@@ -96,7 +102,7 @@
 #pragma unroll
         for (int ai = 0; ai < 2; ++ai)
 #pragma unroll
-            for (int m = 0; m < 4; ++m) { const size_t row = (size_t)(row0 + ai * HALF + m * 16); const bf16_t* gp = P + row * INC + C_GB + col0; bf16_t* op = O + row * DM + col0;
+            for (int m = 0; m < 4; ++m) { const size_t row = (size_t)(row0 + ai * HALF + m * 16); const bf16_t* gp = P + PG_OFF + row * GPITCH + DM + col0; bf16_t* op = O + row * DM + col0;
 #pragma unroll
                 for (int bj = 0; bj < 2; ++bj) { const u32x4 b = *(const u32x4*)(gp + bj * HALF);
                     const f32x4 v0 = acc[ai][bj][m][0], v1 = acc[ai][bj][m][1];
@@ -125,8 +131,8 @@
 };
 
 template <class Epi, class Sched, bool ALIGN_EPI = true>
-__device__ __forceinline__ void gemm_phase(PG8_LAS unsigned char* lds, const Gemm g, const Sched& S, const Epi& E) {
-    int tid = threadIdx.x; asm volatile("" : "+v"(tid));
+__device__ __forceinline__ void gemm_phase(PG8_LAS unsigned char* lds, const Gemm g, const Sched& S, const Epi& E, int tid) {
+    asm volatile("" : "+v"(tid));
     const int wid = __builtin_amdgcn_readfirstlane(tid >> 6), lane = tid & 63, wr = wid >> 2, wc = wid & 3, fr = lane & 15, fq = lane >> 4;
     const int K = g.K, nt = K / BK;
     unsigned voffA[2], voffB[2];
@@ -265,106 +271,13 @@
         o8[64 * j] = (unsigned long long)pk2(v[j].x * rstd * gg.x, v[j].y * rstd * gg.y) | ((unsigned long long)pk2(v[j].z * rstd * gg.z, v[j].w * rstd * gg.w) << 32); }
 }
 
-__device__ __forceinline__ void ld_row64(const bf16* p, float (&f)[64]) {
-#pragma unroll
-    for (int c = 0; c < 8; ++c) { const v4u w = *(const v4u*)(p + 8 * c);
-        f[8 * c + 0] = bflo(w.x); f[8 * c + 1] = bfhi(w.x); f[8 * c + 2] = bflo(w.y); f[8 * c + 3] = bfhi(w.y);
-        f[8 * c + 4] = bflo(w.z); f[8 * c + 5] = bfhi(w.z); f[8 * c + 6] = bflo(w.w); f[8 * c + 7] = bfhi(w.w); }
-}
-__device__ __forceinline__ float dot_row64(const bf16* p, const float (&q)[64]) {
-    float s0 = 0.f, s1 = 0.f;
-#pragma unroll
-    for (int c = 0; c < 8; ++c) { const v4u w = *(const v4u*)(p + 8 * c);
-        s0 += q[8 * c + 0] * bflo(w.x); s1 += q[8 * c + 1] * bfhi(w.x); s0 += q[8 * c + 2] * bflo(w.y); s1 += q[8 * c + 3] * bfhi(w.y);
-        s0 += q[8 * c + 4] * bflo(w.z); s1 += q[8 * c + 5] * bfhi(w.z); s0 += q[8 * c + 6] * bflo(w.w); s1 += q[8 * c + 7] * bfhi(w.w); }
-    return s0 + s1;
-}
-__device__ __forceinline__ void axpy_row64(const bf16* p, float a, float (&o)[64]) {
-#pragma unroll
-    for (int c = 0; c < 8; ++c) { const v4u w = *(const v4u*)(p + 8 * c);
-        o[8 * c + 0] += a * bflo(w.x); o[8 * c + 1] += a * bfhi(w.x); o[8 * c + 2] += a * bflo(w.y); o[8 * c + 3] += a * bfhi(w.y);
-        o[8 * c + 4] += a * bflo(w.z); o[8 * c + 5] += a * bfhi(w.z); o[8 * c + 6] += a * bflo(w.w); o[8 * c + 7] += a * bfhi(w.w); }
-}
 __device__ __forceinline__ float siluf_(float x) { return x * __builtin_amdgcn_rcpf(1.0f + __builtin_amdgcn_exp2f(-x * LOG2E)); }
-
-__device__ __forceinline__ void naive_attn_a(const bf16* P, bf16* G, float* LSE, long gtid, long nthr) {
-    for (long idx = gtid; idx < (long)MS * NHA; idx += nthr) {
-        const int hA = (int)(idx / MS), row = (int)(idx % MS), g = hA / 6, j = hA % 6;
-        const int d = (g == 0) ? 1 : (g == 1 ? 4 : 16), L = SEQ / d;
-        const int sb = row / SEQ, t = row % SEQ, mq = t / d, r = t % d;
-        const float slope = exp2f(-8.0f * (float)(g + 3 * j + 1) / 18.0f) * LOG2E * (float)d;
-        float q[64], o[64];
-        ld_row64(P + (size_t)row * INC + C_QA + hA * 64, q);
-#pragma unroll
-        for (int e = 0; e < 64; ++e) o[e] = 0.f;
-        float m = -1e30f, l = 0.f;
-        const int lo = mq - 64 < 0 ? 0 : mq - 64, hi = mq + 64 > L - 1 ? L - 1 : mq + 64;
-        for (int mk = lo; mk <= hi; ++mk) {
-            const size_t krow = (size_t)(sb * SEQ + mk * d + r);
-            const int off = mk > mq ? mk - mq : mq - mk;
-            const float s = dot_row64(P + krow * INC + C_KA + hA * 64, q) - slope * (float)off;
-            const float mn = fmaxf(m, s), cr = __builtin_amdgcn_exp2f(m - mn), p = __builtin_amdgcn_exp2f(s - mn);
-            l = l * cr + p; m = mn;
-#pragma unroll
-            for (int e = 0; e < 64; ++e) o[e] *= cr;
-            axpy_row64(P + krow * INC + C_VA + hA * 64, p, o);
-        }
-        const float rl = 1.0f / l;
-        bf16* op = G + (size_t)row * GW + hA * 64;
-#pragma unroll
-        for (int c = 0; c < 8; ++c) { v4u w; w.x = pk2(o[8 * c] * rl, o[8 * c + 1] * rl); w.y = pk2(o[8 * c + 2] * rl, o[8 * c + 3] * rl); w.z = pk2(o[8 * c + 4] * rl, o[8 * c + 5] * rl); w.w = pk2(o[8 * c + 6] * rl, o[8 * c + 7] * rl); *(v4u*)(op + 8 * c) = w; }
-        LSE[(size_t)row * NHA + hA] = m + log2f(l);
-    }
-}
-__device__ __forceinline__ void naive_attn_b(const bf16* P, bf16* G, const float* rpb, long gtid, long nthr) {
-    for (long idx = gtid; idx < (long)MS * NHB; idx += nthr) {
-        const int h = (int)(idx / MS), row = (int)(idx % MS);
-        const int sb = row / SEQ, t = row % SEQ, r = t / 64, c = t % 64;
-        const int rs = r - 4 < 0 ? 0 : (r - 4 > 24 ? 24 : r - 4), cs = c - 8 < 0 ? 0 : (c - 8 > 48 ? 48 : c - 8);
-        float q[64], o[64];
-        ld_row64(P + (size_t)row * INC + C_QB + h * 64, q);
-#pragma unroll
-        for (int e = 0; e < 64; ++e) o[e] = 0.f;
-        float m = -1e30f, l = 0.f;
-        for (int kk = 0; kk < 128; ++kk) {
-            const int kr = rs + (kk >> 4), kc = cs + (kk & 15);
-            const size_t krow = (size_t)(sb * SEQ + kr * 64 + kc);
-            const float bias = rpb[(h * 15 + (kr - r + 7)) * 31 + (kc - c + 15)] * LOG2E;
-            const float s = dot_row64(P + krow * INC + C_KB + h * 64, q) + bias;
-            const float mn = fmaxf(m, s), cr = __builtin_amdgcn_exp2f(m - mn), p = __builtin_amdgcn_exp2f(s - mn);
-            l = l * cr + p; m = mn;
-#pragma unroll
-            for (int e = 0; e < 64; ++e) o[e] *= cr;
-            axpy_row64(P + krow * INC + C_VB + h * 64, p, o);
-        }
-        const float rl = 1.0f / l;
-        float z[64]; ld_row64(P + (size_t)row * INC + C_ZB + h * 64, z);
-        bf16* op = G + (size_t)row * GW + WA + h * 64;
-#pragma unroll
-        for (int cc = 0; cc < 8; ++cc) { v4u w;
-            w.x = pk2(o[8 * cc] * rl * siluf_(z[8 * cc]), o[8 * cc + 1] * rl * siluf_(z[8 * cc + 1])); w.y = pk2(o[8 * cc + 2] * rl * siluf_(z[8 * cc + 2]), o[8 * cc + 3] * rl * siluf_(z[8 * cc + 3]));
-            w.z = pk2(o[8 * cc + 4] * rl * siluf_(z[8 * cc + 4]), o[8 * cc + 5] * rl * siluf_(z[8 * cc + 5])); w.w = pk2(o[8 * cc + 6] * rl * siluf_(z[8 * cc + 6]), o[8 * cc + 7] * rl * siluf_(z[8 * cc + 7]));
-            *(v4u*)(op + 8 * cc) = w; }
-    }
-}
-__device__ __forceinline__ void combine_a(const bf16* P, bf16* G, const float* LSE, long gtid, long nthr) {
-    for (long idx = gtid; idx < (long)MS * NHA * 8; idx += nthr) {
-        const int c8 = (int)(idx & 7), hA = (int)((idx >> 3) % NHA), row = (int)((idx >> 3) / NHA), j = hA % 6;
-        const float l0 = LSE[(size_t)row * NHA + j], l1 = LSE[(size_t)row * NHA + 6 + j], l2 = LSE[(size_t)row * NHA + 12 + j], lm = fmaxf(l0, fmaxf(l1, l2));
-        const float e0 = __builtin_amdgcn_exp2f(l0 - lm), e1 = __builtin_amdgcn_exp2f(l1 - lm), e2 = __builtin_amdgcn_exp2f(l2 - lm);
-        const float mine = hA < 6 ? e0 : (hA < 12 ? e1 : e2), alpha = mine / (e0 + e1 + e2);
-        bf16* gp = G + (size_t)row * GW + hA * 64 + c8 * 8; const v4u o = *(const v4u*)gp, z = *(const v4u*)(P + (size_t)row * INC + C_ZA + hA * 64 + c8 * 8);
-        v4u w; w.x = pk2(bflo(o.x) * alpha * siluf_(bflo(z.x)), bfhi(o.x) * alpha * siluf_(bfhi(z.x))); w.y = pk2(bflo(o.y) * alpha * siluf_(bflo(z.y)), bfhi(o.y) * alpha * siluf_(bfhi(z.y)));
-        w.z = pk2(bflo(o.z) * alpha * siluf_(bflo(z.z)), bfhi(o.z) * alpha * siluf_(bfhi(z.z))); w.w = pk2(bflo(o.w) * alpha * siluf_(bflo(z.w)), bfhi(o.w) * alpha * siluf_(bfhi(z.w)));
-        *(v4u*)gp = w;
-    }
-}
-
 
 typedef short bf16x8v __attribute__((ext_vector_type(8)));
 typedef float f32x16 __attribute__((ext_vector_type(16)));
 typedef short s16x4 __attribute__((ext_vector_type(4)));
-constexpr int ATT_VSLOT = 0, ATT_RPB = 65536, ATT_LSE = ATT_RPB + 26112, ATT_ITEM = ATT_LSE + 6144;
+constexpr int HD = 64;
+constexpr int ATT_VSLOT = 0, ATT_RPB = 65536, ATT_LSE = ATT_RPB + NHB * 16 * 64 * 4, ATT_ITEM = ATT_LSE + 6144;
 constexpr int NA_UNITS = SLAB_SEQ * 6 * 4;
 constexpr int NB_ITEMS = SLAB_SEQ * NHB * 8;
 __device__ __forceinline__ s16x4 vtr(LAS const char* p) { return __builtin_bit_cast(s16x4, __builtin_amdgcn_ds_read_tr16_b64_v4i16((LAS s16x4*)p)); }
@@ -379,15 +292,18 @@
     for (int s4 = 0; s4 < 4; ++s4) sT = __builtin_amdgcn_mfma_f32_32x32x16_bf16(kf[s4], qf[s4], sT, 0, 0, 0);
     return sT;
 }
-__device__ __forceinline__ void softmax_pv(f32x16& sT, f32x16 (&oT)[2], float& m, float& l, LAS const char* vtrb) {
+template <bool CM>
+__device__ __forceinline__ void softmax_pv(f32x16& sT, f32x16 (&oT)[2], float& m, float& l, LAS const char* vtrb, bool live, const float (&colm)[16]) {
     float tm = fmaxf(fmaxf(sT[0], sT[1]), fmaxf(sT[2], sT[3]));
 #pragma unroll
     for (int e = 4; e < 16; e += 4) tm = fmaxf(tm, fmaxf(fmaxf(sT[e], sT[e + 1]), fmaxf(sT[e + 2], sT[e + 3])));
-    tm = fmaxf(tm, __shfl_xor(tm, 32));
+    { const auto rr = __builtin_amdgcn_permlane32_swap(__float_as_uint(tm), __float_as_uint(tm), false, false); tm = fmaxf(__uint_as_float(rr[0]), __uint_as_float(rr[1])); }
+    tm = live ? tm : -1e30f;
     const float mn = fmaxf(m, tm), cr = __builtin_amdgcn_exp2f(m - mn); m = mn;
+    const float mref = live ? mn : 1e30f;
     float ps = 0.f;
 #pragma unroll
-    for (int e = 0; e < 16; ++e) { sT[e] = __builtin_amdgcn_exp2f(sT[e] - mn); ps += sT[e]; }
+    for (int e = 0; e < 16; ++e) { float p = __builtin_amdgcn_exp2f(sT[e] - mref); if (CM) p *= colm[e]; sT[e] = p; ps += p; }
     l = l * cr + ps;
 #pragma unroll
     for (int e = 0; e < 16; ++e) { oT[0][e] *= cr; oT[1][e] *= cr; }
@@ -401,48 +317,48 @@
             const bf16x8v vf = (bf16x8v){lo[0], lo[1], lo[2], lo[3], hi[0], hi[1], hi[2], hi[3]};
             oT[dt] = __builtin_amdgcn_mfma_f32_32x32x16_bf16(vf, pf[s2], oT[dt], 0, 0, 0); }
 }
-#define ATT_VWRITE(slot, vc) do { _Pragma("unroll") for (int i_ = 0; i_ < 4; ++i_) { const int idx_ = i_ * 64 + lane, key_ = idx_ >> 3, cc_ = idx_ & 7; \
+#define ATT_VWRITE(slot, vc) do { int lw_ = lane; asm volatile("" : "+v"(lw_)); _Pragma("unroll") for (int i_ = 0; i_ < 4; ++i_) { const int key_ = (lw_ >> 3) + 8 * i_, cc_ = lw_ & 7; \
         *(LAS v4u*)((slot) + (cc_ >> 2) * 2048 + key_ * 64 + (cc_ & 3) * 16) = vc[i_]; } } while (0)
 
 __device__ __forceinline__ void attn_a_wave_unit(const bf16* P, bf16* G, LAS float* lseT, LAS char* vslots, int sb, int j, int c, int wu, int lane) {
+    asm volatile("" : "+v"(lane));
     const int g = wu >> 4, u = wu & 15, dsh = 2 * g, d = 1 << dsh, Lq = SEQ >> dsh;
     const int r = u & (d - 1), n = u >> dsh, m0 = (512 >> dsh) * c + 32 * n, hA = g * 6 + j;
     const float slope_d = __builtin_amdgcn_exp2f(-8.0f * (float)(g + 3 * j + 1) / 18.0f) * LOG2E * (float)d;
     const int r32 = lane & 31, hi = lane >> 5;
     const size_t seqrow = (size_t)sb * SEQ;
     const int tq = (m0 + r32) * d + r;
-    const bf16* qp = P + (seqrow + tq) * INC + C_QA + hA * 64 + 8 * hi;
+    const bf16* qp = P + ((size_t)(H_QA + hA) * MS + seqrow + tq) * 64 + 8 * hi;
     bf16x8v qf[4];
 #pragma unroll
     for (int s4 = 0; s4 < 4; ++s4) qf[s4] = *(const bf16x8v*)(qp + 16 * s4);
-    const bf16* kbase = P + seqrow * INC + C_KA + hA * 64 + 8 * hi; const bf16* vbase = P + seqrow * INC + C_VA + hA * 64;
+    const char* Pb = (const char*)P;
+    const unsigned kbase0 = (unsigned)((((size_t)(H_KA + hA) * MS + seqrow) * 64) * 2), vbase = (unsigned)((((size_t)(H_VA + hA) * MS + seqrow) * 64) * 2);
     f32x16 oT[2];
 #pragma unroll
     for (int e = 0; e < 16; ++e) { oT[0][e] = 0.f; oT[1][e] = 0.f; }
     float m = -1e30f, l = 0.f;
-    bf16x8v kfn[4]; v4u vcn[4];
-#define A_ISSUE(kt) do { const int mk_ = clampi(m0 - 64 + 32 * (kt) + r32, 0, Lq - 1); const bf16* kp_ = kbase + (size_t)(mk_ * d + r) * INC; \
-        _Pragma("unroll") for (int s4 = 0; s4 < 4; ++s4) kfn[s4] = *(const bf16x8v*)(kp_ + 16 * s4); \
-        _Pragma("unroll") for (int i_ = 0; i_ < 4; ++i_) { const int idx_ = i_ * 64 + lane, key_ = idx_ >> 3, cc_ = idx_ & 7; const int mv_ = clampi(m0 - 64 + 32 * (kt) + key_, 0, Lq - 1); \
-            vcn[i_] = *(const v4u*)(vbase + (size_t)(mv_ * d + r) * INC + cc_ * 8); } } while (0)
-    A_ISSUE(0);
+    bf16x8v kfA[4], kfB[4], kfC[4]; v4u vcA[4], vcB[4], vcC[4];
+#define A_LOAD(kt, KF, VC) do { int ln_ = lane; asm volatile("" : "+v"(ln_)); const int r32_ = ln_ & 31, hi_ = ln_ >> 5; \
+        const int mk_ = clampi(m0 - 64 + 32 * (kt) + r32_, 0, Lq - 1); const unsigned ko_ = kbase0 + (unsigned)(16 * hi_) + (unsigned)(mk_ * d + r) * (unsigned)(HD * 2); \
+        _Pragma("unroll") for (int s4 = 0; s4 < 4; ++s4) KF[s4] = *(const bf16x8v*)(Pb + ko_ + 32 * s4); \
+        _Pragma("unroll") for (int i_ = 0; i_ < 4; ++i_) { const int key_ = (ln_ >> 3) + 8 * i_, cc_ = ln_ & 7; const int mv_ = clampi(m0 - 64 + 32 * (kt) + key_, 0, Lq - 1); \
+            VC[i_] = *(const v4u*)(Pb + vbase + (unsigned)(mv_ * d + r) * (unsigned)(HD * 2) + cc_ * 16); } } while (0)
     LAS const char* vtr0 = vslots + ((lane >> 4) & 1) * 32 + (lane & 3) * 8 + (4 * hi + ((lane & 15) >> 2)) * 64;
-    for (int kt = 0; kt < 5; ++kt) {
-        bf16x8v kf[4]; v4u vc[4];
-#pragma unroll
-        for (int s4 = 0; s4 < 4; ++s4) { kf[s4] = kfn[s4]; vc[s4] = vcn[s4]; }
-        if (kt < 4) A_ISSUE(kt + 1);
-        LAS char* slot = vslots + (kt & 1) * 4096;
-        ATT_VWRITE(slot, vc);
-        f32x16 sT = qk_tile(kf, qf);
-        const int ob = 32 * kt - 64 - r32 + 4 * hi, mb = m0 - 64 + 32 * kt + 4 * hi;
-#pragma unroll
-        for (int e = 0; e < 16; ++e) { const int ko = (e & 3) + 8 * (e >> 2), off = ob + ko, mk = mb + ko, ao = off < 0 ? -off : off;
-            const bool valid = (ao <= 64) && (mk >= 0) && (mk < Lq);
-            sT[e] = valid ? sT[e] - slope_d * (float)ao : -1e30f; }
-        softmax_pv(sT, oT, m, l, vtr0 + (kt & 1) * 4096);
-    }
-#undef A_ISSUE
+#define A_STEP(kt, KF, VC) do { { LAS char* slot_ = vslots + ((kt) & 1) * 4096; ATT_VWRITE(slot_, VC); f32x16 sT = qk_tile(KF, qf); \
+        if ((kt) + 3 < 5) A_LOAD((kt) + 3, KF, VC); \
+        int lm_ = lane; asm volatile("" : "+v"(lm_)); const int r32m_ = lm_ & 31, him_ = lm_ >> 5; \
+        const float obf_ = (float)(32 * (kt) - 64 - r32m_ + 4 * him_); \
+        _Pragma("unroll") for (int e = 0; e < 16; ++e) { const float of_ = obf_ + (float)((e & 3) + 8 * (e >> 2)); sT[e] = sT[e] - slope_d * __builtin_fabsf(of_); } \
+        if ((kt) == 0) { _Pragma("unroll") for (int e = 0; e < 16; ++e) { const int ko = (e & 3) + 8 * (e >> 2); sT[e] = (ko + 4 * him_ >= r32m_) ? sT[e] : -1e30f; } } \
+        if ((kt) == 4) { _Pragma("unroll") for (int e = 0; e < 16; ++e) { const int ko = (e & 3) + 8 * (e >> 2); sT[e] = (ko + 4 * him_ <= r32m_) ? sT[e] : -1e30f; } } \
+        const int mt_ = m0 - 64 + 32 * (kt); const bool live_ = (mt_ >= 0) & (mt_ < Lq);         \
+        softmax_pv<false>(sT, oT, m, l, vtr0 + ((kt) & 1) * 4096, live_, nocm); } } while (0)
+    const float nocm[16] = {};
+    A_LOAD(0, kfA, vcA); A_LOAD(1, kfB, vcB); A_LOAD(2, kfC, vcC);
+    A_STEP(0, kfA, vcA); A_STEP(1, kfB, vcB); A_STEP(2, kfC, vcC); A_STEP(3, kfA, vcA); A_STEP(4, kfB, vcB);
+#undef A_LOAD
+#undef A_STEP
     const float lt = l + __shfl_xor(l, 32), inv = 1.0f / lt;
     bf16* op = G + (seqrow + tq) * GW + hA * 64 + 4 * hi;
 #pragma unroll
@@ -453,48 +369,48 @@
     if (hi == 0) lseT[(tq - 512 * c) * 3 + g] = m + __builtin_amdgcn_logf(lt);
 }
 __device__ __forceinline__ void attn_b_wave_unit(const bf16* P, bf16* G, LAS const float* rpbL, LAS char* vslots, int sb, int h, int rp, int cb, int lane) {
+    asm volatile("" : "+v"(lane));
     const int r32 = lane & 31, hi = lane >> 5;
     const int r0 = 2 * rp, qr = r0 + (r32 >> 4), qc = 16 * cb + (r32 & 15);
     const int rs_q = clampi(qr - 4, 0, 24), cs_q = clampi(qc - 8, 0, 48);
     const int rsA = clampi(r0 - 4, 0, 24), rsB = clampi(r0 - 3, 0, 24), nk = rsB - rsA + 8, s0 = clampi(16 * cb - 8, 0, 32);
     const size_t seqrow = (size_t)sb * SEQ;
     const int tq = qr * 64 + qc;
-    const bf16* qp = P + (seqrow + tq) * INC + C_QB + h * 64 + 8 * hi;
+    const bf16* qp = P + ((size_t)(H_QB + h) * MS + seqrow + tq) * 64 + 8 * hi;
     bf16x8v qf[4];
 #pragma unroll
     for (int s4 = 0; s4 < 4; ++s4) qf[s4] = *(const bf16x8v*)(qp + 16 * s4);
-    const bf16* kbase = P + (seqrow + s0) * INC + C_KB + h * 64 + 8 * hi; const bf16* vbase = P + (seqrow + s0) * INC + C_VB + h * 64;
+    const char* Pb = (const char*)P;
+    const unsigned kbase0 = (unsigned)((((size_t)(H_KB + h) * MS + seqrow + s0) * 64) * 2), vbase = (unsigned)((((size_t)(H_VB + h) * MS + seqrow + s0) * 64) * 2);
     f32x16 oT[2];
 #pragma unroll
     for (int e = 0; e < 16; ++e) { oT[0][e] = 0.f; oT[1][e] = 0.f; }
     float m = -1e30f, l = 0.f;
-    bf16x8v kfn[4]; v4u vcn[4];
-#define B_ISSUE(kt) do { const bf16* kp_ = kbase + (size_t)((rsA + (kt)) * 64 + r32) * INC; \
-        _Pragma("unroll") for (int s4 = 0; s4 < 4; ++s4) kfn[s4] = *(const bf16x8v*)(kp_ + 16 * s4); \
-        _Pragma("unroll") for (int i_ = 0; i_ < 4; ++i_) { const int idx_ = i_ * 64 + lane, key_ = idx_ >> 3, cc_ = idx_ & 7; \
-            vcn[i_] = *(const v4u*)(vbase + (size_t)((rsA + (kt)) * 64 + key_) * INC + cc_ * 8); } } while (0)
-    B_ISSUE(0);
+    bf16x8v kfA[4], kfB[4], kfC[4]; v4u vcA[4], vcB[4], vcC[4];
+#define B_LOAD(kt, KF, VC) do { int ln_ = lane; asm volatile("" : "+v"(ln_)); const int r32_ = ln_ & 31, hi_ = ln_ >> 5; \
+        const int krl_ = (rsA + (kt)) > 31 ? 31 : (rsA + (kt)); const unsigned ko_ = kbase0 + (unsigned)(16 * hi_) + (unsigned)(krl_ * 64 + r32_) * (unsigned)(HD * 2); \
+        _Pragma("unroll") for (int s4 = 0; s4 < 4; ++s4) KF[s4] = *(const bf16x8v*)(Pb + ko_ + 32 * s4); \
+        _Pragma("unroll") for (int i_ = 0; i_ < 4; ++i_) { const int key_ = (ln_ >> 3) + 8 * i_, cc_ = ln_ & 7; \
+            VC[i_] = *(const v4u*)(Pb + vbase + (unsigned)(krl_ * 64 + key_) * (unsigned)(HD * 2) + cc_ * 16); } } while (0)
     LAS const char* vtr0 = vslots + ((lane >> 4) & 1) * 32 + (lane & 3) * 8 + (4 * hi + ((lane & 15) >> 2)) * 64;
-    for (int kt = 0; kt < nk; ++kt) {
-        bf16x8v kf[4]; v4u vc[4];
-#pragma unroll
-        for (int s4 = 0; s4 < 4; ++s4) { kf[s4] = kfn[s4]; vc[s4] = vcn[s4]; }
-        if (kt + 1 < nk) B_ISSUE(kt + 1);
-        LAS char* slot = vslots + (kt & 1) * 4096;
-        ATT_VWRITE(slot, vc);
-        f32x16 sT = qk_tile(kf, qf);
-        const int kr = rsA + kt; const bool rowv = (kr >= rs_q) && (kr < rs_q + 8);
-        LAS const float* brow = rpbL + (h * 15 + (kr - qr + 7)) * 31;
-#pragma unroll
-        for (int e = 0; e < 16; ++e) { const int kc = s0 + 4 * hi + (e & 3) + 8 * (e >> 2);
-            const bool valid = rowv && (kc >= cs_q) && (kc < cs_q + 16);
-            const float bias = brow[clampi(kc - qc, -15, 15) + 15];
-            sT[e] = valid ? sT[e] + bias : -1e30f; }
-        softmax_pv(sT, oT, m, l, vtr0 + (kt & 1) * 4096);
-    }
-#undef B_ISSUE
+#define B_STEP(kt, KF, VC) do { { LAS char* slot_ = vslots + ((kt) & 1) * 4096; ATT_VWRITE(slot_, VC); f32x16 sT = qk_tile(KF, qf); \
+        if ((kt) + 3 < 9) B_LOAD((kt) + 3, KF, VC); \
+        int lm_ = lane; asm volatile("" : "+v"(lm_)); const int r32m_ = lm_ & 31, him_ = lm_ >> 5; \
+        const int qr_ = r0 + (r32m_ >> 4), qc_ = 16 * cb + (r32m_ & 15), rsq_ = clampi(qr_ - 4, 0, 24); \
+        const int kr = rsA + (kt); const bool rowv = (kr >= rsq_) & (kr < rsq_ + 8); \
+        LAS const float* bb_ = rpbL + (h * 16 + (kr - qr_ + 7)) * 64 + (s0 + 4 * him_ - qc_ + 31); \
+        _Pragma("unroll") for (int e = 0; e < 16; ++e) sT[e] += bb_[(e & 3) + 8 * (e >> 2)]; \
+        softmax_pv<true>(sT, oT, m, l, vtr0 + ((kt) & 1) * 4096, rowv, colm); } } while (0)
+    float colm[16];
+#pragma unroll
+    for (int e = 0; e < 16; ++e) { const int kc = s0 + 4 * hi + (e & 3) + 8 * (e >> 2); colm[e] = ((kc >= cs_q) & (kc < cs_q + 16)) ? 1.0f : 0.0f; }
+    B_LOAD(0, kfA, vcA); B_LOAD(1, kfB, vcB); B_LOAD(2, kfC, vcC);
+    B_STEP(0, kfA, vcA); B_STEP(1, kfB, vcB); B_STEP(2, kfC, vcC); B_STEP(3, kfA, vcA); B_STEP(4, kfB, vcB); B_STEP(5, kfC, vcC);
+    B_STEP(6, kfA, vcA); B_STEP(7, kfB, vcB); B_STEP(8, kfC, vcC);
+#undef B_LOAD
+#undef B_STEP
     const float lt = l + __shfl_xor(l, 32), inv = 1.0f / lt;
-    const bf16* zp = P + (seqrow + tq) * INC + C_ZB + h * 64 + 4 * hi;
+    const bf16* zp = P + ((size_t)(H_ZB + h) * MS + seqrow + tq) * 64 + 4 * hi;
     bf16* op = G + (seqrow + tq) * GW + WA + h * 64 + 4 * hi;
 #pragma unroll
     for (int dt = 0; dt < 2; ++dt)
@@ -508,7 +424,7 @@
     const int lane = tid & 63, wave = __builtin_amdgcn_readfirstlane(tid >> 6);
     LAS float* rpbL = (LAS float*)(L + ATT_RPB); LAS float* lseT = (LAS float*)(L + ATT_LSE); volatile LAS int* itemw = (volatile LAS int*)(L + ATT_ITEM);
     LAS char* vslots = (LAS char*)(L + ATT_VSLOT + wave * 8192);
-    for (int i = tid; i < NHB * 15 * 31; i += NTHR) rpbL[i] = rpb[i] * LOG2E;
+    for (int i = tid; i < NHB * 16 * 64; i += NTHR) { const int hh = i >> 10, dr = (i >> 6) & 15, x = i & 63; rpbL[i] = (dr < 15 && x >= 16 && x < 47) ? rpb[(hh * 15 + dr) * 31 + x - 16] * LOG2E : 0.f; }
     for (;;) {
         __syncthreads();
         if (tid == 0) *itemw = (int)atomicAdd(ctr, 1u);
@@ -520,15 +436,21 @@
             for (int i = 0; i < 6; ++i) attn_a_wave_unit(P, G, lseT, vslots, sb, j, c, wave + 8 * i, lane);
             __syncthreads();
             const size_t row0 = (size_t)sb * SEQ + 512 * c;
-            for (int e = tid; e < 512 * 24; e += NTHR) {
-                const int tok = e / 24, rem = e - tok * 24, g = rem >> 3, c8 = rem & 7, hA = g * 6 + j;
-                const float l0 = lseT[tok * 3], l1 = lseT[tok * 3 + 1], l2 = lseT[tok * 3 + 2], lm = fmaxf(l0, fmaxf(l1, l2));
-                const float e0 = __builtin_amdgcn_exp2f(l0 - lm), e1 = __builtin_amdgcn_exp2f(l1 - lm), e2 = __builtin_amdgcn_exp2f(l2 - lm);
-                const float alpha = (g == 0 ? e0 : (g == 1 ? e1 : e2)) / (e0 + e1 + e2);
-                bf16* gp = G + (row0 + tok) * GW + hA * 64 + c8 * 8; const v4u o = *(const v4u*)gp, z = *(const v4u*)(P + (row0 + tok) * INC + C_ZA + hA * 64 + c8 * 8);
-                v4u w; w.x = pk2(bflo(o.x) * alpha * siluf_(bflo(z.x)), bfhi(o.x) * alpha * siluf_(bfhi(z.x))); w.y = pk2(bflo(o.y) * alpha * siluf_(bflo(z.y)), bfhi(o.y) * alpha * siluf_(bfhi(z.y)));
-                w.z = pk2(bflo(o.z) * alpha * siluf_(bflo(z.z)), bfhi(o.z) * alpha * siluf_(bfhi(z.z))); w.w = pk2(bflo(o.w) * alpha * siluf_(bflo(z.w)), bfhi(o.w) * alpha * siluf_(bfhi(z.w)));
-                *(v4u*)gp = w;
+#pragma unroll 1
+            for (int e0 = tid; e0 < 512 * 24; e0 += NTHR * 8) {
+                v4u ov[8], zv[8];
+#pragma unroll
+                for (int b8 = 0; b8 < 8; ++b8) { const int e = e0 + b8 * NTHR, tok = e / 24, rem = e - tok * 24, g = rem >> 3, c8 = rem & 7, hA = g * 6 + j;
+                    ov[b8] = *(const v4u*)(G + (row0 + tok) * GW + hA * 64 + c8 * 8); zv[b8] = *(const v4u*)(P + ((size_t)(H_ZA + hA) * MS + row0 + tok) * 64 + c8 * 8); }
+#pragma unroll
+                for (int b8 = 0; b8 < 8; ++b8) { const int e = e0 + b8 * NTHR, tok = e / 24, rem = e - tok * 24, g = rem >> 3, c8 = rem & 7, hA = g * 6 + j;
+                    const float l0 = lseT[tok * 3], l1 = lseT[tok * 3 + 1], l2 = lseT[tok * 3 + 2], lm = fmaxf(l0, fmaxf(l1, l2));
+                    const float e0_ = __builtin_amdgcn_exp2f(l0 - lm), e1_ = __builtin_amdgcn_exp2f(l1 - lm), e2_ = __builtin_amdgcn_exp2f(l2 - lm);
+                    const float alpha = (g == 0 ? e0_ : (g == 1 ? e1_ : e2_)) / (e0_ + e1_ + e2_);
+                    const v4u o = ov[b8], z = zv[b8];
+                    v4u w; w.x = pk2(bflo(o.x) * alpha * siluf_(bflo(z.x)), bfhi(o.x) * alpha * siluf_(bfhi(z.x))); w.y = pk2(bflo(o.y) * alpha * siluf_(bflo(z.y)), bfhi(o.y) * alpha * siluf_(bfhi(z.y)));
+                    w.z = pk2(bflo(o.z) * alpha * siluf_(bflo(z.z)), bfhi(o.z) * alpha * siluf_(bfhi(z.z))); w.w = pk2(bflo(o.w) * alpha * siluf_(bflo(z.w)), bfhi(o.w) * alpha * siluf_(bfhi(z.w)));
+                    *(v4u*)(G + (row0 + tok) * GW + hA * 64 + c8 * 8) = w; }
             }
         } else {
             const int it = item - NA_UNITS, sb = it / (NHB * 8), h = (it >> 3) % NHB, pr = it & 7;
@@ -552,9 +474,9 @@
 #define XB_SPIN(cond, bar) do { unsigned _sp = 0; while (cond) { __builtin_amdgcn_s_sleep(1); \
     if ((++_sp & 255u) == 0u) { if (xb_ld(&(bar)[XB_TMO])) break; if (_sp > XB_SPIN_CAP) { atomicAdd(&(bar)[XB_TMO], 1u); break; } } } } while (0)
 struct XcdBarrier { unsigned* bar; unsigned x; volatile LAS unsigned* st; };
-__device__ __forceinline__ XcdBarrier xcd_barrier_post(unsigned* bar, volatile LAS unsigned* st) {
+__device__ __forceinline__ XcdBarrier xcd_barrier_post(unsigned* bar, volatile LAS unsigned* st, bool leader) {
     XcdBarrier b; b.bar = bar; b.x = xb_xcc_id(); b.st = st;
-    if (threadIdx.x == 0) (void)xb_add(&bar[XB_XCNT(b.x)], 1u);
+    if (leader) (void)xb_add(&bar[XB_XCNT(b.x)], 1u);
     return b;
 }
 __device__ __forceinline__ void xcd_barrier_complete(unsigned* bar, unsigned x, unsigned& nloc, unsigned& nx) {
@@ -562,7 +484,7 @@
     unsigned sum, cnt, mine, sp = 0u;
     for (;;) {
         sum = 0u; cnt = 0u; mine = 0u;
-#pragma unroll
+#pragma unroll 1
         for (unsigned j = 0; j < 16; ++j) { const unsigned c = xb_ld(&bar[XB_XCNT(j)]); sum += c; cnt += (c > 0u) ? 1u : 0u; mine = (j == x) ? c : mine; }
         if (sum == G) break;
         __builtin_amdgcn_s_sleep(1);
@@ -570,11 +492,11 @@
     }
     nloc = mine > 0u ? mine : 1u; nx = cnt > 0u ? cnt : 1u;
 }
-__device__ __forceinline__ void xcd_barrier(const XcdBarrier& b) {
+__device__ __forceinline__ void xcd_barrier(const XcdBarrier& b, bool leader) {
     asm volatile("s_waitcnt vmcnt(0)" ::: "memory");
     __syncthreads();
-    if (threadIdx.x == 0) {
-        unsigned* bar = b.bar;
+    if (leader) {
+        unsigned* bar = b.bar; asm volatile("" : "+s"(bar));
         __builtin_amdgcn_s_waitcnt(0);
         unsigned nloc = b.st[0], nx = b.st[1];
         if (nloc == 0u) { xcd_barrier_complete(bar, b.x, nloc, nx); b.st[0] = nloc; b.st[1] = nx; }
@@ -605,13 +527,15 @@
     cg::grid_group grid = cg::this_grid();
     LAS unsigned char* L = (LAS unsigned char*)lds;
     volatile LAS unsigned* MISC = (volatile LAS unsigned*)(L + LDS_BYTES - 64);
-    if (threadIdx.x < 16) MISC[threadIdx.x] = 0u;
-    __syncthreads();
-    XcdBarrier xbar = xcd_barrier_post((unsigned*)(args.ws + WS_CTL) + 4096, MISC + 8);
-#define GRID_BAR() xcd_barrier(xbar)
     const int G = gridDim.x, bx = blockIdx.x;
+    const int wave_s = __builtin_amdgcn_readfirstlane(threadIdx.x >> 6);
+    XcdBarrier xbar;
+    { const int t0 = threadIdx.x; if (t0 < 16) MISC[t0] = 0u;
+      __syncthreads();
+      xbar = xcd_barrier_post((unsigned*)(args.ws + WS_CTL) + 4096, MISC + 8, t0 == 0); }
+#define GRID_BAR() do { int l_; asm volatile("v_mbcnt_lo_u32_b32 %0, -1, 0\n\tv_mbcnt_hi_u32_b32 %0, -1, %0" : "=v"(l_)); xcd_barrier(xbar, wave_s == 0 && l_ == 0); } while (0)
     const int NGW = G * NWAVES; const long nthr = (long)G * NTHR;
-#define PHASE_IDS() int tid = threadIdx.x; asm volatile("" : "+v"(tid)); const int lane = tid & 63, wave = __builtin_amdgcn_readfirstlane(tid >> 6), gw = bx * NWAVES + wave; const long gtid = (long)bx * NTHR + tid; (void)lane; (void)gw; (void)gtid
+#define PHASE_IDS() int lane; asm volatile("v_mbcnt_lo_u32_b32 %0, -1, 0\n\tv_mbcnt_hi_u32_b32 %0, -1, %0" : "=v"(lane)); const int wave = wave_s, tid = wave * 64 + lane, gw = bx * NWAVES + wave; const long gtid = (long)bx * NTHR + tid; (void)gw; (void)gtid
     unsigned char* ws = args.ws;
     const float *xp = args.in[0], *xs = args.in[1], *norm_pre = args.in[2], *w_in = args.in[3], *b_gate = args.in[4], *rpb = args.in[5], *w_pa = args.in[6], *w_pb = args.in[7], *w_out = args.in[8], *norm_post = args.in[9];
     bf16* WIN = (bf16*)(ws + WS_WIN); bf16* WAB = (bf16*)(ws + WS_WAB); bf16* WOUT = (bf16*)(ws + WS_WOUT);
@@ -641,22 +565,15 @@
         { PHASE_IDS(); for (int m = gw; m < MS; m += NGW) rms_row_to_bf16(xsl + (size_t)m * DM, norm_pre, XN + (size_t)m * DM, lane); }
         if (s == 0) grid.sync(); else GRID_BAR();
         { pg8::Gemm g{XNp, WINp, MS, INC, DM}; pg8::StaticOrder S; S.init(MS, INC, G, bx); pg8::EpiProj E{PROJ, b_gate};
-          pg8::gemm_phase<pg8::EpiProj, pg8::StaticOrder>(L, g, S, E); }
+          PHASE_IDS(); pg8::gemm_phase<pg8::EpiProj, pg8::StaticOrder>(L, g, S, E, tid); }
         GRID_BAR();
-#ifdef NAIVE_MIXERS
-        { PHASE_IDS(); naive_attn_a(PROJ, GB_, LSE, gtid, nthr); }
-        { PHASE_IDS(); naive_attn_b(PROJ, GB_, rpb, gtid, nthr); }
-        GRID_BAR();
-        { PHASE_IDS(); combine_a(PROJ, GB_, LSE, gtid, nthr); }
-#else
         { PHASE_IDS(); mixer_phase(L, PROJ, GB_, rpb, CTR + s, tid); }
-#endif
         GRID_BAR();
         { pg8::Gemm g{Gp, WABp, MS, DM, GW}; pg8::StaticOrder S; S.init(MS, DM, G, bx); pg8::EpiGate E{PROJ, MG};
-          pg8::gemm_phase<pg8::EpiGate, pg8::StaticOrder>(L, g, S, E); }
+          PHASE_IDS(); pg8::gemm_phase<pg8::EpiGate, pg8::StaticOrder>(L, g, S, E, tid); }
         GRID_BAR();
         { pg8::Gemm g{MGp, WOUTp, MS, DM, DM}; pg8::StaticOrder S; S.init(MS, DM, G, bx); pg8::EpiOut E{osl, sssl};
-          pg8::gemm_phase<pg8::EpiOut, pg8::StaticOrder>(L, g, S, E); }
+          PHASE_IDS(); pg8::gemm_phase<pg8::EpiOut, pg8::StaticOrder>(L, g, S, E, tid); }
         GRID_BAR();
         { PHASE_IDS();
         for (int m = gw; m < MS; m += NGW) {
```

New measurement: 4.112 ms. 1.06x faster.
